# Kernel optimization log

Hardware: AMD Instinct MI355X
Metric: run time of the kernel (lower is better)

Reference implementation:

```python
"""Two-layer interleaved hybrid streaming-encoder trunk (chunk-causal, CHUNK = 64).

Layer i uses token mixer (i mod 2): layer 0 = multi-scale retention (RetNet,
chunkwise-recurrent form), layer 1 = Mamba-2 SSD mixer (grouped B/C, causal
depthwise conv, SiLU gate, chunked scan). Every layer is followed by a dense
squared-ReLU MLP. Every sub-layer uses sandwich RMSNorm:
    h = h + RMSNorm_post(sublayer(RMSNorm_pre(h))).

Inputs : x (BATCH, SEQ, D_MODEL) float32 plus per-layer parameters (stacked on a
         leading layer axis per parameter family).
Output : (BATCH, SEQ, D_MODEL).
"""
import math
import jax, jax.numpy as jnp
from jax import lax

D_MODEL = 2048
BATCH = 2
SEQ = 8192
DEPTH = 2

CHUNK = 64
N_MIXERS = 2
N_RET_LAYERS = (DEPTH + 1) // 2
N_SSD_LAYERS = DEPTH // 2
RMS_EPS = 1e-6

RET_HEAD_DK = 256
RET_HEADS = D_MODEL // RET_HEAD_DK
RET_QK = RET_HEADS * RET_HEAD_DK
RET_HEAD_DV = 2 * RET_HEAD_DK
RET_V = RET_HEADS * RET_HEAD_DV
RET_IN = 2 * RET_QK + 2 * RET_V
ROPE_BASE = 10000.0
GN_EPS = 1e-5

SSD_EXPAND = 2
SSD_D_INNER = SSD_EXPAND * D_MODEL
SSD_HEADDIM = 64
SSD_HEADS = SSD_D_INNER // SSD_HEADDIM
SSD_GROUPS = 8
SSD_HEADS_PER_GROUP = SSD_HEADS // SSD_GROUPS
SSD_STATE = 128
SSD_CONV_W = 4
SSD_CONV_DIM = SSD_D_INNER + 2 * SSD_GROUPS * SSD_STATE
SSD_IN = SSD_D_INNER + SSD_CONV_DIM + SSD_HEADS
SSD_NORM_GROUPS = SSD_GROUPS

D_FF = 4 * D_MODEL


def rms_norm(x, w):
    xf = x.astype(jnp.float32)
    y = xf * lax.rsqrt(jnp.mean(xf * xf, axis=-1, keepdims=True) + RMS_EPS)
    return (y * w.astype(jnp.float32)).astype(x.dtype)


def to_chunks(t):
    b, s = t.shape[:2]
    return jnp.moveaxis(t.reshape(b, s // CHUNK, CHUNK, *t.shape[2:]), 1, 0)


def from_chunks(t):
    t = jnp.moveaxis(t, 0, 1)
    return t.reshape(t.shape[0], t.shape[1] * t.shape[2], *t.shape[3:])


def rotary(t, pos):
    half = t.shape[-1] // 2
    inv_freq = ROPE_BASE ** (-jnp.arange(half, dtype=jnp.float32) / half)
    ang = pos.astype(jnp.float32)[:, None] * inv_freq[None, :]
    cos = jnp.cos(ang)[None, :, None, :]
    sin = jnp.sin(ang)[None, :, None, :]
    t1, t2 = t[..., :half], t[..., half:]
    return jnp.concatenate([t1 * cos - t2 * sin, t1 * sin + t2 * cos], axis=-1)


def retention_mixer(u, w_in, gn_w, w_out):
    """Multi-scale retention, chunkwise-recurrent, chunk-causal.
    Within a chunk: decay gamma^|n-m| (whole chunk visible); across chunks the
    standard RetNet recurrence R_i = gamma^B R_{i-1} + K^T (V * zeta)."""
    b, s, _ = u.shape
    f32 = jnp.float32
    proj = u @ w_in
    q, k, v, g = jnp.split(proj, [RET_QK, 2 * RET_QK, 2 * RET_QK + RET_V], axis=-1)
    pos = jnp.arange(s)
    q = rotary(q.astype(f32).reshape(b, s, RET_HEADS, RET_HEAD_DK), pos)
    k = rotary(k.astype(f32).reshape(b, s, RET_HEADS, RET_HEAD_DK), pos) * (RET_HEAD_DK ** -0.5)
    v = v.astype(f32).reshape(b, s, RET_HEADS, RET_HEAD_DV)

    log_gamma = jnp.log1p(-jnp.exp2(-5.0 - jnp.arange(RET_HEADS, dtype=f32)))
    idx = jnp.arange(CHUNK, dtype=f32)
    dist = jnp.abs(idx[:, None] - idx[None, :])
    dmat = jnp.exp(dist[None] * log_gamma[:, None, None])
    xi = jnp.exp((idx[:, None] + 1.0) * log_gamma[None, :])
    zeta = jnp.exp((CHUNK - 1.0 - idx)[:, None] * log_gamma[None, :])
    chunk_decay = jnp.exp(CHUNK * log_gamma)

    def step(state, inp):
        qc, kc, vc = inp
        scores = jnp.einsum('blhd,bmhd->bhlm', qc, kc) * dmat[None]
        inner = jnp.einsum('bhlm,bmhv->blhv', scores, vc)
        cross = jnp.einsum('blhd,bhdv->blhv', qc, state) * xi[None, :, :, None]
        state = state * chunk_decay[None, :, None, None] + jnp.einsum(
            'bmhd,bmhv->bhdv', kc * zeta[None, :, :, None], vc)
        return state, inner + cross

    state0 = jnp.zeros((b, RET_HEADS, RET_HEAD_DK, RET_HEAD_DV), f32)
    _, o = lax.scan(step, state0, (to_chunks(q), to_chunks(k), to_chunks(v)))
    o = from_chunks(o)
    mu = jnp.mean(o, axis=-1, keepdims=True)
    var = jnp.mean(jnp.square(o - mu), axis=-1, keepdims=True)
    o = ((o - mu) * lax.rsqrt(var + GN_EPS)).reshape(b, s, RET_V) * gn_w.astype(f32)
    y = jax.nn.silu(g.astype(f32)) * o
    return y.astype(u.dtype) @ w_out


def causal_depthwise_conv(t, w, bias):
    s = t.shape[1]
    width = w.shape[0]
    tp = jnp.pad(t, ((0, 0), (width - 1, 0), (0, 0)))
    out = bias[None, None, :]
    for tap in range(width):
        out = out + tp[:, tap:tap + s, :] * w[tap][None, None, :]
    return out


def ssd_mixer(u, w_in, conv_w, conv_b, dt_bias, a_log, d_skip, norm_w, w_out):
    """Mamba-2 SSD mixer with grouped B/C, chunked scan over CHUNK-frame chunks."""
    b, s, _ = u.shape
    f32 = jnp.float32
    G, R, P, N = SSD_GROUPS, SSD_HEADS_PER_GROUP, SSD_HEADDIM, SSD_STATE
    proj = u @ w_in
    z, xbc, dt = jnp.split(proj, [SSD_D_INNER, SSD_D_INNER + SSD_CONV_DIM], axis=-1)
    xbc = jax.nn.silu(causal_depthwise_conv(xbc, conv_w, conv_b))
    xs, bm, cm = jnp.split(xbc, [SSD_D_INNER, SSD_D_INNER + G * N], axis=-1)
    xs = xs.astype(f32).reshape(b, s, G, R, P)
    bm = bm.astype(f32).reshape(b, s, G, N)
    cm = cm.astype(f32).reshape(b, s, G, N)
    dt = jax.nn.softplus(dt.astype(f32) + dt_bias.astype(f32)).reshape(b, s, G, R)
    a = -jnp.exp(a_log.astype(f32)).reshape(G, R)
    da = dt * a[None, None]
    xdt = xs * dt[..., None]
    tril = jnp.tril(jnp.ones((CHUNK, CHUNK), dtype=bool))

    def step(state, inp):
        xc, ac, bc, cc = inp
        acum = jnp.cumsum(ac, axis=1)
        seg = acum[:, :, None] - acum[:, None, :]
        lmat = jnp.exp(jnp.where(tril[None, :, :, None, None], seg, -jnp.inf))
        cb = jnp.einsum('blgn,bsgn->blsg', cc, bc)
        y_diag = jnp.einsum('blsgr,bsgrp->blgrp', cb[..., None] * lmat, xc)
        y_off = jnp.einsum('blgn,bgrpn->blgrp', cc, state) * jnp.exp(acum)[..., None]
        decay_to_end = jnp.exp(acum[:, -1:] - acum)
        state = state * jnp.exp(acum[:, -1])[..., None, None] + jnp.einsum(
            'bsgn,bsgrp->bgrpn', bc, xc * decay_to_end[..., None])
        return state, y_diag + y_off

    state0 = jnp.zeros((b, G, R, P, N), f32)
    _, ys = lax.scan(step, state0, (to_chunks(xdt), to_chunks(da), to_chunks(bm), to_chunks(cm)))
    y = from_chunks(ys) + d_skip.astype(f32).reshape(G, R)[None, None, :, :, None] * xs
    y = y.reshape(b, s, SSD_D_INNER) * jax.nn.silu(z.astype(f32))
    yg = y.reshape(b, s, SSD_NORM_GROUPS, SSD_D_INNER // SSD_NORM_GROUPS)
    yg = yg * lax.rsqrt(jnp.mean(yg * yg, axis=-1, keepdims=True) + RMS_EPS)
    y = yg.reshape(b, s, SSD_D_INNER) * norm_w.astype(f32)
    return y.astype(u.dtype) @ w_out


def sq_relu_mlp(u, w_up, w_down):
    h = jax.nn.relu(u @ w_up)
    return (h * h) @ w_down


def setup_inputs(seed: int = 0) -> dict:
    key = jax.random.key(seed)
    ks = jax.random.split(key, 20)
    f32 = jnp.float32

    def nrm(k, shape, scale):
        return jax.random.normal(k, shape, f32) * scale

    def gain(k, shape):
        return 1.0 + 0.05 * jax.random.normal(k, shape, f32)

    x = jax.random.normal(ks[0], (BATCH, SEQ, D_MODEL), f32)
    norm_mix_pre = gain(ks[1], (DEPTH, D_MODEL))
    norm_mix_post = gain(ks[2], (DEPTH, D_MODEL))
    norm_ffn_pre = gain(ks[3], (DEPTH, D_MODEL))
    norm_ffn_post = gain(ks[4], (DEPTH, D_MODEL))

    ret_w_in = nrm(ks[5], (N_RET_LAYERS, D_MODEL, RET_IN), D_MODEL ** -0.5)
    ret_gn_w = gain(ks[6], (N_RET_LAYERS, RET_V))
    ret_w_out = nrm(ks[7], (N_RET_LAYERS, RET_V, D_MODEL), RET_V ** -0.5)

    ssd_w_in = nrm(ks[8], (N_SSD_LAYERS, D_MODEL, SSD_IN), D_MODEL ** -0.5)
    ssd_conv_w = nrm(ks[9], (N_SSD_LAYERS, SSD_CONV_W, SSD_CONV_DIM), SSD_CONV_W ** -0.5)
    ssd_conv_b = nrm(ks[10], (N_SSD_LAYERS, SSD_CONV_DIM), 0.02)
    dt0 = jnp.exp(jax.random.uniform(ks[11], (N_SSD_LAYERS, SSD_HEADS), f32,
                                     math.log(1e-3), math.log(1e-1)))
    ssd_dt_bias = dt0 + jnp.log(-jnp.expm1(-dt0))
    ssd_a_log = jnp.log(jax.random.uniform(ks[12], (N_SSD_LAYERS, SSD_HEADS), f32, 1.0, 16.0))
    ssd_d = gain(ks[13], (N_SSD_LAYERS, SSD_HEADS))
    ssd_norm_w = gain(ks[14], (N_SSD_LAYERS, SSD_D_INNER))
    ssd_w_out = nrm(ks[15], (N_SSD_LAYERS, SSD_D_INNER, D_MODEL), SSD_D_INNER ** -0.5)

    mlp_w_up = nrm(ks[16], (DEPTH, D_MODEL, D_FF), D_MODEL ** -0.5)
    mlp_w_down = nrm(ks[17], (DEPTH, D_FF, D_MODEL), D_FF ** -0.5)

    return {"x": x,
            "norm_mix_pre": norm_mix_pre, "norm_mix_post": norm_mix_post,
            "norm_ffn_pre": norm_ffn_pre, "norm_ffn_post": norm_ffn_post,
            "ret_w_in": ret_w_in, "ret_gn_w": ret_gn_w, "ret_w_out": ret_w_out,
            "ssd_w_in": ssd_w_in, "ssd_conv_w": ssd_conv_w, "ssd_conv_b": ssd_conv_b,
            "ssd_dt_bias": ssd_dt_bias, "ssd_a_log": ssd_a_log, "ssd_d": ssd_d,
            "ssd_norm_w": ssd_norm_w, "ssd_w_out": ssd_w_out,
            "mlp_w_up": mlp_w_up, "mlp_w_down": mlp_w_down}


def reference(x, norm_mix_pre, norm_mix_post, norm_ffn_pre, norm_ffn_post,
              ret_w_in, ret_gn_w, ret_w_out,
              ssd_w_in, ssd_conv_w, ssd_conv_b, ssd_dt_bias, ssd_a_log, ssd_d,
              ssd_norm_w, ssd_w_out, mlp_w_up, mlp_w_down):
    h = x
    for i in range(DEPTH):
        j = i // N_MIXERS
        u = rms_norm(h, norm_mix_pre[i])
        if i % N_MIXERS == 0:
            m = retention_mixer(u, ret_w_in[j], ret_gn_w[j], ret_w_out[j])
        else:
            m = ssd_mixer(u, ssd_w_in[j], ssd_conv_w[j], ssd_conv_b[j], ssd_dt_bias[j],
                          ssd_a_log[j], ssd_d[j], ssd_norm_w[j], ssd_w_out[j])
        h = h + rms_norm(m, norm_mix_post[i])
        u = rms_norm(h, norm_ffn_pre[i])
        h = h + rms_norm(sq_relu_mlp(u, mlp_w_up[i], mlp_w_down[i]), norm_ffn_post[i])
    return h
```

## Files before the change

### kernel.hip

```cpp
#include <hip/hip_runtime.h>
#include <hip/hip_cooperative_groups.h>
#include <cstdio>
namespace cg = cooperative_groups;

#define LAS __attribute__((address_space(3)))
typedef unsigned short bf16_t;
typedef short bf16x8 __attribute__((ext_vector_type(8)));
typedef short s16x4 __attribute__((ext_vector_type(4)));
typedef float f32x4 __attribute__((ext_vector_type(4)));
typedef float f32x2 __attribute__((ext_vector_type(2)));
typedef unsigned u32x4 __attribute__((ext_vector_type(4)));
typedef unsigned u32x2 __attribute__((ext_vector_type(2)));

constexpr int T = 16384, DM = 2048, SEQ = 8192;
constexpr int RIN = 12288;
constexpr int SIN = 10304, SINP = 10496;
constexpr int DFF = 8192;
constexpr int NTHREADS = 512;
constexpr int LDS_STAGE = 131072;
constexpr int LDS_BYTES = LDS_STAGE + 16;

constexpr size_t OFF_WA = 0;
constexpr size_t OFF_WB = 50331648;
constexpr size_t OFF_ACT = OFF_WB + 33554432;
constexpr size_t ACT_BYTES = 402653184;
constexpr size_t HID_BYTES = 268435456;
constexpr size_t OFF_R2 = OFF_ACT + ACT_BYTES;
constexpr size_t R2_BYTES = 134217728;
constexpr size_t OFF_ROT = OFF_R2 + 67108864;
constexpr size_t OFF_HALO = OFF_R2 + 67108864;
constexpr size_t OFF_DTV = OFF_R2 + 67108864 + 16777216;
constexpr size_t OFF_BAR = OFF_R2 + 100663296;
constexpr size_t WS_END = OFF_R2 + R2_BYTES;

__device__ __forceinline__ unsigned f2bf(float f) { unsigned u = __float_as_uint(f); return (u + 0x7fffu + ((u >> 16) & 1u)) >> 16; }
__device__ __forceinline__ unsigned pk2(float lo, float hi) { return f2bf(lo) | (f2bf(hi) << 16); }
__device__ __forceinline__ float bflo(unsigned w) { return __uint_as_float(w << 16); }
__device__ __forceinline__ float bfhi(unsigned w) { return __uint_as_float(w & 0xffff0000u); }
__device__ __forceinline__ float bf2f(bf16_t b) { return __uint_as_float(((unsigned)b) << 16); }
__device__ __forceinline__ unsigned cvt_pk_bf16(float lo, float hi) { unsigned r; asm volatile("v_cvt_pk_bf16_f32 %0, %1, %2" : "=v"(r) : "v"(lo), "v"(hi)); return r; }
__device__ __forceinline__ float wave_sum(float v) {
#pragma unroll
    for (int o = 32; o >= 1; o >>= 1) v += __shfl_xor(v, o);
    return v;
}
__device__ __forceinline__ int otid() { int t = threadIdx.x; asm volatile("" : "+v"(t)); return t; }
__device__ __forceinline__ float silu(float x) { return x / (1.0f + __expf(-x)); }

__device__ __forceinline__ bf16x8 tr_frag(LAS unsigned char* img, int rs, int kbase, int n0, int lane) {
    const int g = lane >> 4, q = (lane & 15) >> 2, p = lane & 3;
    LAS unsigned char* a0 = img + (kbase + 8 * g + q) * rs + (n0 + 4 * p) * 2;
    s16x4 a = __builtin_amdgcn_ds_read_tr16_b64_v4i16((LAS s16x4*)a0);
    s16x4 b = __builtin_amdgcn_ds_read_tr16_b64_v4i16((LAS s16x4*)(a0 + 4 * rs));
    bf16x8 r = {a[0], a[1], a[2], a[3], b[0], b[1], b[2], b[3]};
    return r;
}

namespace pg8 {
constexpr int BM = 256, BK = 64, HALF = 128, HTB = HALF * BK * 2, STAGE_BYTES = 8 * HTB, NXCD = 8, WGM = 8;
__device__ __forceinline__ int lds_byte(int r, int c) { const int st = (r >> 4) * 2 + (c >> 5), rr = r & 15, cc = c & 31, ob = rr * 64 + cc * 2; return st * 1024 + (ob ^ (((ob >> 9) & 1) << 5)); }
__device__ __forceinline__ void stage_rc(int b, int& R, int& C) { const int st = b / 1024, sb = b % 1024, swz = sb ^ (((sb >> 9) & 1) << 5); R = (st >> 1) * 16 + swz / 64; C = (st & 1) * 32 + (swz % 64) / 2; }
__device__ __forceinline__ int perm32(int rho) { const int n = rho >> 4, i = rho & 15; return 8 * (i >> 2) + 4 * n + (i & 3); }
struct Unit { int pm, pn; };
struct Gemm { const bf16_t* A; const bf16_t* Bt; int M, N, K, lda; int kind; void* out; int ldc; const float* rot; };
struct StaticOrder {
    int nM, nN, nwg, G, c;
    __device__ void init(int M, int N, int G_, int c_) { nM = M / BM; nN = N / BM; nwg = nM * nN; G = G_; c = c_; }
    __device__ bool next(int i, Unit& u) const {
        const long L = (long)i * G + c; if (L >= nwg) return false;
        int wgid = (int)L; { const int q = nwg / NXCD, r = nwg % NXCD, xcd = wgid % NXCD, off = wgid / NXCD; wgid = (xcd < r ? xcd * (q + 1) : r * (q + 1) + (xcd - r) * q) + off; }
        const int nig = WGM * nN, gid = wgid / nig, fm = gid * WGM, gsz = (nM - fm) < WGM ? (nM - fm) : WGM;
        u.pm = fm + ((wgid % nig) % gsz); u.pn = (wgid % nig) / gsz; return true;
    }
};

template <int KIND> __device__ __forceinline__ void epilogue(const Gemm& g, const f32x4 (&acc)[2][2][4][2], const Unit& u, int wr, int wc, int fr, int fq) {
    if constexpr (KIND == 0) {
        float* C = (float*)g.out; const int ldc = g.ldc;
        const int row0 = u.pm * BM + wr * 64 + fr, col0 = u.pn * BM + wc * 32 + 4 * fq;
#pragma unroll
        for (int ai = 0; ai < 2; ++ai)
#pragma unroll
            for (int m = 0; m < 4; ++m) { float* rowp = C + (size_t)(row0 + ai * HALF + m * 16) * ldc + col0;
#pragma unroll
                for (int bj = 0; bj < 2; ++bj)
#pragma unroll
                    for (int n = 0; n < 2; ++n) *(f32x4*)(rowp + bj * HALF + n * 16) = acc[ai][bj][m][n]; }
    } else {
        bf16_t* O = (bf16_t*)g.out; const int ldc = g.ldc;
        const int row0 = u.pm * BM + wr * 64 + fr, col0 = u.pn * BM + wc * 32 + 8 * fq;
        const bool isrot = (KIND == 3) && (u.pn < 16);
        const float sc = (u.pn >= 8) ? 0.0625f : 1.0f;
        constexpr bool relu2 = (KIND == 2);
#pragma unroll
        for (int ai = 0; ai < 2; ++ai)
#pragma unroll
            for (int m = 0; m < 4; ++m) {
                const int row = row0 + ai * HALF + m * 16;
                bf16_t* rowp = O + (size_t)row * ldc + col0;
                const int pos = row & (SEQ - 1);
#pragma unroll
                for (int bj = 0; bj < 2; ++bj) {
                    f32x4 v0 = acc[ai][bj][m][0], v1 = acc[ai][bj][m][1];
                    if (relu2) {
#pragma unroll
                        for (int j = 0; j < 4; ++j) { const float a = fmaxf(v0[j], 0.f), b = fmaxf(v1[j], 0.f); v0[j] = a * a; v1[j] = b * b; }
                    }
                    if (isrot) {
                        const float* rp = g.rot + ((size_t)pos * 128 + 64 * bj + 16 * wc + 4 * fq) * 2;
                        const f32x4 c0 = *(const f32x4*)rp, c1 = *(const f32x4*)(rp + 4);
                        f32x4 r0, r1;
                        r0[0] = v0[0] * c0[0] - v0[1] * c0[1]; r0[1] = v0[0] * c0[1] + v0[1] * c0[0];
                        r0[2] = v0[2] * c0[2] - v0[3] * c0[3]; r0[3] = v0[2] * c0[3] + v0[3] * c0[2];
                        r1[0] = v1[0] * c1[0] - v1[1] * c1[1]; r1[1] = v1[0] * c1[1] + v1[1] * c1[0];
                        r1[2] = v1[2] * c1[2] - v1[3] * c1[3]; r1[3] = v1[2] * c1[3] + v1[3] * c1[2];
                        v0 = r0 * sc; v1 = r1 * sc;
                    }
                    u32x4 w; w.x = cvt_pk_bf16(v0[0], v0[1]); w.y = cvt_pk_bf16(v0[2], v0[3]); w.z = cvt_pk_bf16(v1[0], v1[1]); w.w = cvt_pk_bf16(v1[2], v1[3]);
                    *(u32x4*)(rowp + bj * HALF) = w;
                }
            }
    }
}

template <int KIND> __device__ __forceinline__ void gemm_phase(LAS unsigned char* lds, const Gemm g, const StaticOrder& S) {
    const int tid = otid(), wid = __builtin_amdgcn_readfirstlane(tid >> 6), lane = tid & 63, wr = wid >> 2, wc = wid & 3, fr = lane & 15, fq = lane >> 4;
    const int K = g.K, nt = K / BK, lda = g.lda;
    constexpr bool perm = KIND != 0;
    unsigned voffA[2], voffB[2];
#pragma unroll
    for (int i = 0; i < 2; ++i) { int R, C; stage_rc(tid * 16 + i * 8192, R, C); const int Rb = perm ? ((R & ~31) + perm32(R & 31)) : R;
        voffA[i] = (unsigned)(R * lda + C) * 2u; voffB[i] = (unsigned)(Rb * K + C) * 2u; }
    const size_t kstep = (size_t)(BK * 2);
    const size_t hstepA = (size_t)HALF * lda * 2, hstepB = (size_t)HALF * K * 2;
    const size_t tstepA = 2 * hstepA, tstepB = 2 * hstepB;
    const unsigned ldsw = (unsigned)wid * 1024u;
    const int aoff = lds_byte(wr * 64 + fr, fq * 8), boff = lds_byte(wc * 32 + fr, fq * 8);
#define PG8_SA(b, h) (((b) * 2 + (h)) * HTB)
#define PG8_SB(b, h) ((4 + (b) * 2 + (h)) * HTB)
#define PG8_STAGE(bufoff, gbase, voff) do { _Pragma("unroll") for (int _i = 0; _i < 2; ++_i) \
        __builtin_amdgcn_global_load_lds((const unsigned*)((const char*)(gbase) + (voff)[_i]), (LAS unsigned*)(lds + (bufoff) + ldsw + _i * 8192), 16, 0, 0); } while (0)
#define PG8_LDA(dst, b, h) do { _Pragma("unroll") for (int m = 0; m < 4; ++m) _Pragma("unroll") for (int k = 0; k < 2; ++k) dst[m][k] = *(const LAS bf16x8*)(lds + PG8_SA(b, h) + aoff + m * 2048 + k * 1024); } while (0)
#define PG8_LDB(dst, b, h) do { _Pragma("unroll") for (int n = 0; n < 2; ++n) _Pragma("unroll") for (int k = 0; k < 2; ++k) dst[n][k] = *(const LAS bf16x8*)(lds + PG8_SB(b, h) + boff + n * 2048 + k * 1024); } while (0)
#define PG8_MMA(ai, bj, At, Bt) do { __builtin_amdgcn_s_setprio(1); _Pragma("unroll") for (int m = 0; m < 4; ++m) _Pragma("unroll") for (int n = 0; n < 2; ++n) _Pragma("unroll") for (int k = 0; k < 2; ++k) \
        acc[ai][bj][m][n] = __builtin_amdgcn_mfma_f32_16x16x32_bf16(Bt[n][k], At[m][k], acc[ai][bj][m][n], 0, 0, 0); __builtin_amdgcn_s_setprio(0); } while (0)
#define PG8_WAIT_V(n) asm volatile("s_waitcnt vmcnt(" #n ")" ::: "memory")
#define PG8_WAIT_L(n) asm volatile("s_waitcnt lgkmcnt(" #n ")" ::: "memory")
#define PG8_BAR __builtin_amdgcn_s_barrier()
#define PG8_SCHED __builtin_amdgcn_sched_barrier(0)
    Unit cur, nxt; int ui = 0;
    if (!S.next(0, cur)) return;
    f32x4 acc[2][2][4][2];
#pragma unroll
    for (int a = 0; a < 2; ++a)
#pragma unroll
        for (int b = 0; b < 2; ++b)
#pragma unroll
            for (int m = 0; m < 4; ++m)
#pragma unroll
                for (int n = 0; n < 2; ++n) acc[a][b][m][n] = (f32x4){0.f, 0.f, 0.f, 0.f};
    bf16x8 At[4][2], B0[2][2], B1[2][2];
    const char* cA = (const char*)g.A + (size_t)cur.pm * tstepA; const char* cB = (const char*)g.Bt + (size_t)cur.pn * tstepB;
    PG8_STAGE(PG8_SB(0, 0), cB, voffB); PG8_STAGE(PG8_SA(0, 0), cA, voffA); PG8_STAGE(PG8_SB(0, 1), cB + hstepB, voffB); PG8_STAGE(PG8_SA(0, 1), cA + hstepA, voffA);
    if (wr == 1) PG8_BAR;
    PG8_WAIT_V(4); PG8_BAR;
    PG8_STAGE(PG8_SB(1, 0), cB + kstep, voffB); PG8_STAGE(PG8_SA(1, 0), cA + kstep, voffA); PG8_STAGE(PG8_SB(1, 1), cB + hstepB + kstep, voffB);
    PG8_WAIT_V(6); PG8_BAR;
    for (;;) {
        const bool has_next = S.next(ui + 1, nxt);
        const char* nA = has_next ? (const char*)g.A + (size_t)nxt.pm * tstepA : cA; const char* nB = has_next ? (const char*)g.Bt + (size_t)nxt.pn * tstepB : cB;
        for (int t = 0; t < nt; t += 2) {
            const bool last = (t == nt - 2);
            const char* a1 = cA + (size_t)(t + 1) * kstep;
            const char* a2 = last ? nA : cA + (size_t)(t + 2) * kstep; const char* b2 = last ? nB : cB + (size_t)(t + 2) * kstep;
            const char* a3 = a2 + kstep; const char* b3 = b2 + kstep;
            PG8_LDB(B0, 0, 0); PG8_SCHED; PG8_LDA(At, 0, 0); PG8_STAGE(PG8_SA(1, 1), a1 + hstepA, voffA);
            PG8_WAIT_L(8); PG8_BAR; PG8_WAIT_L(0); PG8_MMA(0, 0, At, B0); PG8_BAR; PG8_SCHED;
            PG8_LDB(B1, 0, 1); PG8_STAGE(PG8_SB(0, 0), b2, voffB);
            PG8_BAR; PG8_WAIT_L(0); PG8_MMA(0, 1, At, B1); PG8_BAR;
            PG8_LDA(At, 0, 1); PG8_STAGE(PG8_SA(0, 0), a2, voffA);
            PG8_BAR; PG8_WAIT_L(0); PG8_MMA(1, 0, At, B0); PG8_BAR; PG8_SCHED;
            PG8_STAGE(PG8_SB(0, 1), b2 + hstepB, voffB);
            PG8_WAIT_V(6); PG8_BAR; PG8_MMA(1, 1, At, B1); PG8_BAR;
            PG8_LDB(B0, 1, 0); PG8_SCHED; PG8_LDA(At, 1, 0); PG8_STAGE(PG8_SA(0, 1), a2 + hstepA, voffA);
            PG8_WAIT_L(8); PG8_BAR; PG8_WAIT_L(0); PG8_MMA(0, 0, At, B0); PG8_BAR; PG8_SCHED;
            PG8_LDB(B1, 1, 1); PG8_STAGE(PG8_SB(1, 0), b3, voffB);
            PG8_BAR; PG8_WAIT_L(0); PG8_MMA(0, 1, At, B1); PG8_BAR;
            PG8_LDA(At, 1, 1); PG8_STAGE(PG8_SA(1, 0), a3, voffA);
            PG8_BAR; PG8_WAIT_L(0); PG8_MMA(1, 0, At, B0); PG8_BAR; PG8_SCHED;
            PG8_STAGE(PG8_SB(1, 1), b3 + hstepB, voffB);
            PG8_WAIT_V(6); PG8_BAR; PG8_MMA(1, 1, At, B1); PG8_BAR;
        }
        epilogue<KIND>(g, acc, cur, wr, wc, fr, fq);
        if (!has_next) break;
#pragma unroll
        for (int a = 0; a < 2; ++a)
#pragma unroll
            for (int b = 0; b < 2; ++b)
#pragma unroll
                for (int m = 0; m < 4; ++m)
#pragma unroll
                    for (int n = 0; n < 2; ++n) acc[a][b][m][n] = (f32x4){0.f, 0.f, 0.f, 0.f};
        cur = nxt; cA = nA; cB = nB; ++ui;
    }
    PG8_WAIT_V(0);
    if (wr == 0) PG8_BAR;
    PG8_BAR;
#undef PG8_SA
#undef PG8_SB
#undef PG8_STAGE
#undef PG8_LDA
#undef PG8_LDB
#undef PG8_MMA
#undef PG8_WAIT_V
#undef PG8_WAIT_L
#undef PG8_BAR
#undef PG8_SCHED
}
}

struct ConvDesc { const float* src; bf16_t* dst; int K, Nsrc, Ndst, permq; };
__device__ __forceinline__ void convert_w(const ConvDesc& c, LAS unsigned char* lds, int wg, int G) {
    const int tid = otid();
    constexpr int RS = 144;
    const int nnt = c.Ndst / 128, ntile = (c.K / 64) * nnt;
    const int c4 = tid & 31, kq = tid >> 5;
    f32x4 r[4];
#define CW_LOAD(u_) do { const int nt_ = (u_) % nnt, kt_ = (u_) / nnt; const int col_ = nt_ * 128 + c4 * 4; \
        const float* sp_ = c.src + (size_t)(kt_ * 64 + kq * 4) * c.Nsrc + col_; const bool ok_ = col_ < c.Nsrc; \
        _Pragma("unroll") for (int i_ = 0; i_ < 4; ++i_) r[i_] = ok_ ? *(const f32x4*)(sp_ + (size_t)i_ * c.Nsrc) : (f32x4){0.f, 0.f, 0.f, 0.f}; } while (0)
    int u = wg;
    if (u < ntile) CW_LOAD(u);
    while (u < ntile) {
#pragma unroll
        for (int e = 0; e < 4; ++e) { u32x2 w; w.x = pk2(r[0][e], r[1][e]); w.y = pk2(r[2][e], r[3][e]); *(LAS u32x2*)(lds + (c4 * 4 + e) * RS + kq * 8) = w; }
        const int un = u + G;
        if (un < ntile) CW_LOAD(un);
        __syncthreads();
        {
            const int nt = u % nnt, kt = u / nnt, n0 = nt * 128;
            const bool pm = c.permq && n0 < 4096;
#pragma unroll
            for (int i = 0; i < 2; ++i) { const int idx = i * 512 + tid, row = idx >> 3, kb = idx & 7;
                const u32x4 v = *(const LAS u32x4*)(lds + row * RS + kb * 16);
                const int drow = pm ? ((n0 & ~255) + 2 * row + ((n0 >> 7) & 1)) : (n0 + row);
                *(u32x4*)(c.dst + (size_t)drow * c.K + kt * 64 + kb * 8) = v; }
        }
        __syncthreads();
        u = un;
    }
#undef CW_LOAD
}

struct NormDesc { int mode; const void* m; const float* hres; float* hout; const float* wpost; const float* wpre; bf16_t* ub; };
__device__ __forceinline__ void norm_pass(const NormDesc& d, int wg, int G) {
    const int tid_ = otid(); const int wave = tid_ >> 6, lane = tid_ & 63;
    for (int row = wg * 8 + wave; row < T; row += G * 8) {
        const size_t ro = (size_t)row * DM;
        float v[4][8]; float ss = 0.f;
        if (d.mode == 0) {
#pragma unroll
            for (int i = 0; i < 4; ++i) { const int c = (i * 64 + lane) * 8; const f32x4 a = *(const f32x4*)((const float*)d.m + ro + c), b = *(const f32x4*)((const float*)d.m + ro + c + 4);
#pragma unroll
                for (int e = 0; e < 4; ++e) { v[i][e] = a[e]; v[i][4 + e] = b[e]; } }
        } else {
#pragma unroll
            for (int i = 0; i < 4; ++i) { const int c = (i * 64 + lane) * 8; const u32x4 a = *(const u32x4*)((const bf16_t*)d.m + ro + c);
                v[i][0] = bflo(a.x); v[i][1] = bfhi(a.x); v[i][2] = bflo(a.y); v[i][3] = bfhi(a.y); v[i][4] = bflo(a.z); v[i][5] = bfhi(a.z); v[i][6] = bflo(a.w); v[i][7] = bfhi(a.w); }
        }
#pragma unroll
        for (int i = 0; i < 4; ++i)
#pragma unroll
            for (int e = 0; e < 8; ++e) ss += v[i][e] * v[i][e];
        ss = wave_sum(ss);
        const float r = rsqrtf(ss * (1.0f / DM) + 1e-6f);
        float r2 = r;
        if (d.mode != 0) {
            float s2 = 0.f;
#pragma unroll
            for (int i = 0; i < 4; ++i) { const int c = (i * 64 + lane) * 8;
                const f32x4 w0 = *(const f32x4*)(d.wpost + c), w1 = *(const f32x4*)(d.wpost + c + 4);
                const f32x4 h0 = *(const f32x4*)(d.hres + ro + c), h1 = *(const f32x4*)(d.hres + ro + c + 4);
                f32x4 o0, o1;
#pragma unroll
                for (int e = 0; e < 4; ++e) { o0[e] = h0[e] + v[i][e] * r * w0[e]; o1[e] = h1[e] + v[i][4 + e] * r * w1[e]; v[i][e] = o0[e]; v[i][4 + e] = o1[e]; s2 += o0[e] * o0[e] + o1[e] * o1[e]; }
                *(f32x4*)(d.hout + ro + c) = o0; *(f32x4*)(d.hout + ro + c + 4) = o1; }
            if (d.mode == 1) { s2 = wave_sum(s2); r2 = rsqrtf(s2 * (1.0f / DM) + 1e-6f); }
        }
        if (d.mode != 2) {
#pragma unroll
            for (int i = 0; i < 4; ++i) { const int c = (i * 64 + lane) * 8;
                const f32x4 w0 = *(const f32x4*)(d.wpre + c), w1 = *(const f32x4*)(d.wpre + c + 4);
                u32x4 o; o.x = pk2(v[i][0] * r2 * w0[0], v[i][1] * r2 * w0[1]); o.y = pk2(v[i][2] * r2 * w0[2], v[i][3] * r2 * w0[3]);
                o.z = pk2(v[i][4] * r2 * w1[0], v[i][5] * r2 * w1[1]); o.w = pk2(v[i][6] * r2 * w1[2], v[i][7] * r2 * w1[3]);
                *(u32x4*)(d.ub + ro + c) = o; }
        }
    }
}

__device__ __forceinline__ void rot_table(float* rot, int wg, int G) {
    for (int e = wg * NTHREADS + otid(); e < SEQ * 128; e += G * NTHREADS) {
        const int pos = e >> 7, jf = e & 127;
        const float inv = exp2f(-(float)jf * (13.287712379549449f / 128.0f));
        const float ang = (float)pos * inv;
        const double a = (double)ang; const double k = rint(a * 0.15915494309189535); const float rf = (float)(a - k * 6.283185307179586);
        f32x2 cs; cs.x = cosf(rf); cs.y = sinf(rf);
        *(f32x2*)(rot + 2 * (size_t)e) = cs;
    }
}

__device__ __forceinline__ void ret_scan(bf16_t* proj, LAS unsigned char* lds, int wg, int G) {
    const int tid = otid(), lane = tid & 63, wid = __builtin_amdgcn_readfirstlane(tid >> 6), fr = lane & 15, fq = lane >> 4;
    constexpr int QS = 528, VS = 80, PS = 144;
    LAS unsigned char* Qs = lds; LAS unsigned char* Ks = lds + 33792; LAS unsigned char* Vs = lds + 67584; LAS unsigned char* Vz = lds + 72704;
    LAS unsigned char* Ps = lds + 77824; LAS unsigned char* St = lds + 87040;
    const int lm = wid >> 1, c2 = wid & 1;
    for (int unit = wg; unit < 256; unit += G) {
        const int xc = unit & 7, ii = unit >> 3, bh = xc * 2 + (ii >> 4), vs = ii & 15, b = bh >> 3, h = bh & 7;
        const float lg = log1pf(-exp2f(-5.0f - (float)h));
        float dm[2][4], xi[4];
#pragma unroll
        for (int j = 0; j < 4; ++j) { const int l = lm * 16 + fq * 4 + j; xi[j] = expf((float)(l + 1) * lg);
#pragma unroll
            for (int t = 0; t < 2; ++t) { const int m = (c2 * 2 + t) * 16 + fr; const int dd = l > m ? l - m : m - l; dm[t][j] = expf((float)dd * lg); } }
        const float cdecay = expf(64.0f * lg);
        const int vrow = (tid & 255) >> 2, vch = tid & 3;
        const float zeta = expf((float)(63 - vrow) * lg);
        f32x4 accS[2][2];
#pragma unroll
        for (int a = 0; a < 2; ++a)
#pragma unroll
            for (int c = 0; c < 2; ++c) accS[a][c] = (f32x4){0.f, 0.f, 0.f, 0.f};
        for (int i = tid; i < 16896 / 4; i += NTHREADS) ((LAS unsigned*)St)[i] = 0u;
        const bf16_t* qb = proj + (size_t)(b * SEQ) * RIN + h * 256;
        const bf16_t* kb = qb + 2048;
        bf16_t* vb = proj + (size_t)(b * SEQ) * RIN + 4096 + h * 512 + vs * 32;
        u32x4 rq[4], rk[4], rv;
#pragma unroll
        for (int i = 0; i < 4; ++i) { const int idx = i * 512 + tid, row = idx >> 5, ch = idx & 31; rq[i] = *(const u32x4*)(qb + (size_t)row * RIN + ch * 8); rk[i] = *(const u32x4*)(kb + (size_t)row * RIN + ch * 8); }
        rv = (u32x4){0u, 0u, 0u, 0u};
        if (tid < 256) rv = *(const u32x4*)(vb + (size_t)vrow * RIN + vch * 8);
        for (int c = 0; c < 128; ++c) {
#pragma unroll
            for (int i = 0; i < 4; ++i) { const int idx = i * 512 + tid, row = idx >> 5, ch = idx & 31; *(LAS u32x4*)(Qs + row * QS + ch * 16) = rq[i]; *(LAS u32x4*)(Ks + row * QS + ch * 16) = rk[i]; }
            if (tid < 256) {
                *(LAS u32x4*)(Vs + vrow * VS + vch * 16) = rv;
                u32x4 z; z.x = pk2(bflo(rv.x) * zeta, bfhi(rv.x) * zeta); z.y = pk2(bflo(rv.y) * zeta, bfhi(rv.y) * zeta);
                z.z = pk2(bflo(rv.z) * zeta, bfhi(rv.z) * zeta); z.w = pk2(bflo(rv.w) * zeta, bfhi(rv.w) * zeta);
                *(LAS u32x4*)(Vz + vrow * VS + vch * 16) = z;
            }
            __syncthreads();
            if (c + 1 < 128) {
                const size_t ro = (size_t)(c + 1) * 64 * RIN;
#pragma unroll
                for (int i = 0; i < 4; ++i) { const int idx = i * 512 + tid, row = idx >> 5, ch = idx & 31; rq[i] = *(const u32x4*)(qb + ro + (size_t)row * RIN + ch * 8); rk[i] = *(const u32x4*)(kb + ro + (size_t)row * RIN + ch * 8); }
                if (tid < 256) rv = *(const u32x4*)(vb + ro + (size_t)vrow * RIN + vch * 8);
            }
            f32x4 aP0 = {0.f, 0.f, 0.f, 0.f}, aP1 = {0.f, 0.f, 0.f, 0.f}, aX = {0.f, 0.f, 0.f, 0.f};
#pragma unroll
            for (int ks = 0; ks < 8; ++ks) {
                const bf16x8 a = *(const LAS bf16x8*)(Qs + (lm * 16 + fr) * QS + ks * 64 + fq * 16);
                const bf16x8 b0 = *(const LAS bf16x8*)(Ks + ((c2 * 2 + 0) * 16 + fr) * QS + ks * 64 + fq * 16);
                const bf16x8 b1 = *(const LAS bf16x8*)(Ks + ((c2 * 2 + 1) * 16 + fr) * QS + ks * 64 + fq * 16);
                const bf16x8 bs = *(const LAS bf16x8*)(St + (c2 * 16 + fr) * QS + ks * 64 + fq * 16);
                aP0 = __builtin_amdgcn_mfma_f32_16x16x32_bf16(a, b0, aP0, 0, 0, 0);
                aP1 = __builtin_amdgcn_mfma_f32_16x16x32_bf16(a, b1, aP1, 0, 0, 0);
                aX = __builtin_amdgcn_mfma_f32_16x16x32_bf16(a, bs, aX, 0, 0, 0);
            }
#pragma unroll
            for (int j = 0; j < 4; ++j) { const int l = lm * 16 + fq * 4 + j;
                *(LAS bf16_t*)(Ps + l * PS + ((c2 * 2 + 0) * 16 + fr) * 2) = (bf16_t)f2bf(aP0[j] * dm[0][j]);
                *(LAS bf16_t*)(Ps + l * PS + ((c2 * 2 + 1) * 16 + fr) * 2) = (bf16_t)f2bf(aP1[j] * dm[1][j]); }
            __syncthreads();
            f32x4 aI = {0.f, 0.f, 0.f, 0.f};
#pragma unroll
            for (int ks = 0; ks < 2; ++ks) {
                const bf16x8 a = *(const LAS bf16x8*)(Ps + (lm * 16 + fr) * PS + ks * 64 + fq * 16);
                const bf16x8 bv = tr_frag(Vs, VS, ks * 32, c2 * 16, lane);
                aI = __builtin_amdgcn_mfma_f32_16x16x32_bf16(a, bv, aI, 0, 0, 0);
            }
            {
                bf16_t* ob = vb + (size_t)(c * 64) * RIN + c2 * 16 + fr;
#pragma unroll
                for (int j = 0; j < 4; ++j) { const int l = lm * 16 + fq * 4 + j; ob[(size_t)l * RIN] = (bf16_t)f2bf(aI[j] + aX[j] * xi[j]); }
            }
#pragma unroll
            for (int a = 0; a < 2; ++a)
#pragma unroll
                for (int cc = 0; cc < 2; ++cc) accS[a][cc] *= cdecay;
#pragma unroll
            for (int ks = 0; ks < 2; ++ks) {
                const bf16x8 ad0 = tr_frag(Ks, QS, ks * 32, (wid * 2 + 0) * 16, lane);
                const bf16x8 ad1 = tr_frag(Ks, QS, ks * 32, (wid * 2 + 1) * 16, lane);
                const bf16x8 bv0 = tr_frag(Vz, VS, ks * 32, 0, lane);
                const bf16x8 bv1 = tr_frag(Vz, VS, ks * 32, 16, lane);
                accS[0][0] = __builtin_amdgcn_mfma_f32_16x16x32_bf16(ad0, bv0, accS[0][0], 0, 0, 0);
                accS[0][1] = __builtin_amdgcn_mfma_f32_16x16x32_bf16(ad0, bv1, accS[0][1], 0, 0, 0);
                accS[1][0] = __builtin_amdgcn_mfma_f32_16x16x32_bf16(ad1, bv0, accS[1][0], 0, 0, 0);
                accS[1][1] = __builtin_amdgcn_mfma_f32_16x16x32_bf16(ad1, bv1, accS[1][1], 0, 0, 0);
            }
#pragma unroll
            for (int a = 0; a < 2; ++a)
#pragma unroll
                for (int cc = 0; cc < 2; ++cc) {
                    u32x2 w; w.x = pk2(accS[a][cc][0], accS[a][cc][1]); w.y = pk2(accS[a][cc][2], accS[a][cc][3]);
                    *(LAS u32x2*)(St + (cc * 16 + fr) * QS + ((wid * 2 + a) * 16 + fq * 4) * 2) = w;
                }
            __syncthreads();
        }
    }
}

__device__ __forceinline__ void ret_gn(bf16_t* proj, const float* gnw, int wg, int G) {
    const int tid_ = otid(); const int wave = tid_ >> 6, lane = tid_ & 63;
    for (int pair = wg * 8 + wave; pair < T * 8; pair += G * 8) {
        const int t = pair >> 3, h = pair & 7;
        bf16_t* op = proj + (size_t)t * RIN + 4096 + h * 512 + lane * 8;
        bf16_t* gp = op + 4096;
        const u32x4 ov = *(const u32x4*)op, gv = *(const u32x4*)gp;
        float o[8] = {bflo(ov.x), bfhi(ov.x), bflo(ov.y), bfhi(ov.y), bflo(ov.z), bfhi(ov.z), bflo(ov.w), bfhi(ov.w)};
        float g[8] = {bflo(gv.x), bfhi(gv.x), bflo(gv.y), bfhi(gv.y), bflo(gv.z), bfhi(gv.z), bflo(gv.w), bfhi(gv.w)};
        float s = 0.f;
#pragma unroll
        for (int e = 0; e < 8; ++e) s += o[e];
        const float mu = wave_sum(s) * (1.0f / 512.0f);
        float q = 0.f;
#pragma unroll
        for (int e = 0; e < 8; ++e) { o[e] -= mu; q += o[e] * o[e]; }
        const float rstd = rsqrtf(wave_sum(q) * (1.0f / 512.0f) + 1e-5f);
        const f32x4 w0 = *(const f32x4*)(gnw + h * 512 + lane * 8), w1 = *(const f32x4*)(gnw + h * 512 + lane * 8 + 4);
        float y[8];
#pragma unroll
        for (int e = 0; e < 8; ++e) y[e] = silu(g[e]) * (o[e] * rstd) * (e < 4 ? w0[e & 3] : w1[e & 3]);
        u32x4 w; w.x = pk2(y[0], y[1]); w.y = pk2(y[2], y[3]); w.z = pk2(y[4], y[5]); w.w = pk2(y[6], y[7]);
        *(u32x4*)gp = w;
    }
}

__device__ __forceinline__ void ssd_pre(const bf16_t* proj, bf16_t* halo, float* dtv, const float* dt_bias, int wg, int G) {
    const int gt = wg * NTHREADS + otid(), gs = G * NTHREADS;
    for (int e = gt; e < 256 * 3 * 768; e += gs) {
        const int oc = e % 768, r = (e / 768) % 3, ck = e / (768 * 3);
        const u32x4 v = *(const u32x4*)(proj + (size_t)(ck * 64 + 61 + r) * SINP + 4096 + oc * 8);
        *(u32x4*)(halo + ((size_t)ck * 3 + r) * 6144 + oc * 8) = v;
    }
    for (int e = gt; e < T * 64; e += gs) {
        const int t = e >> 6, hd = e & 63;
        const float x = bf2f(proj[(size_t)t * SINP + 10240 + hd]) + dt_bias[hd];
        dtv[e] = x > 20.f ? x : log1pf(expf(x));
    }
}
__device__ __forceinline__ void ssd_conv(bf16_t* proj, const bf16_t* halo, const float* cw, const float* cb, int wg, int G) {
    const int gt = wg * NTHREADS + otid(), gs = G * NTHREADS;
    for (int e = gt; e < 256 * 768; e += gs) {
        const int oc = e % 768, ck = e / 768, col = oc * 8;
        float w[4][8], bias[8];
#pragma unroll
        for (int tp = 0; tp < 4; ++tp) { const f32x4 a = *(const f32x4*)(cw + tp * 6144 + col), b = *(const f32x4*)(cw + tp * 6144 + col + 4);
#pragma unroll
            for (int i = 0; i < 4; ++i) { w[tp][i] = a[i]; w[tp][4 + i] = b[i]; } }
        { const f32x4 a = *(const f32x4*)(cb + col), b = *(const f32x4*)(cb + col + 4);
#pragma unroll
            for (int i = 0; i < 4; ++i) { bias[i] = a[i]; bias[4 + i] = b[i]; } }
        float p3[8], p2[8], p1[8];
        if ((ck & 127) == 0) {
#pragma unroll
            for (int i = 0; i < 8; ++i) { p3[i] = 0.f; p2[i] = 0.f; p1[i] = 0.f; }
        } else {
            const bf16_t* hp = halo + ((size_t)(ck - 1) * 3) * 6144 + col;
            const u32x4 a = *(const u32x4*)hp, b = *(const u32x4*)(hp + 6144), c = *(const u32x4*)(hp + 2 * 6144);
            p3[0] = bflo(a.x); p3[1] = bfhi(a.x); p3[2] = bflo(a.y); p3[3] = bfhi(a.y); p3[4] = bflo(a.z); p3[5] = bfhi(a.z); p3[6] = bflo(a.w); p3[7] = bfhi(a.w);
            p2[0] = bflo(b.x); p2[1] = bfhi(b.x); p2[2] = bflo(b.y); p2[3] = bfhi(b.y); p2[4] = bflo(b.z); p2[5] = bfhi(b.z); p2[6] = bflo(b.w); p2[7] = bfhi(b.w);
            p1[0] = bflo(c.x); p1[1] = bfhi(c.x); p1[2] = bflo(c.y); p1[3] = bfhi(c.y); p1[4] = bflo(c.z); p1[5] = bfhi(c.z); p1[6] = bflo(c.w); p1[7] = bfhi(c.w);
        }
        bf16_t* rp = proj + (size_t)(ck * 64) * SINP + 4096 + col;
        for (int r = 0; r < 64; ++r) {
            const u32x4 xv = *(const u32x4*)(rp + (size_t)r * SINP);
            float x[8] = {bflo(xv.x), bfhi(xv.x), bflo(xv.y), bfhi(xv.y), bflo(xv.z), bfhi(xv.z), bflo(xv.w), bfhi(xv.w)};
            float y[8];
#pragma unroll
            for (int i = 0; i < 8; ++i) { const float s = bias[i] + w[0][i] * p3[i] + w[1][i] * p2[i] + w[2][i] * p1[i] + w[3][i] * x[i]; y[i] = silu(s); p3[i] = p2[i]; p2[i] = p1[i]; p1[i] = x[i]; }
            u32x4 o; o.x = pk2(y[0], y[1]); o.y = pk2(y[2], y[3]); o.z = pk2(y[4], y[5]); o.w = pk2(y[6], y[7]);
            *(u32x4*)(rp + (size_t)r * SINP) = o;
        }
    }
}

__device__ __forceinline__ void ssd_scan(bf16_t* proj, const float* dtv, const float* a_log, const float* d_skip, LAS unsigned char* lds, int wg, int G) {
    const int tid = otid(), lane = tid & 63, wid = __builtin_amdgcn_readfirstlane(tid >> 6), fr = lane & 15, fq = lane >> 4;
    constexpr int CS = 272, XS = 80, WS = 144;
    LAS unsigned char* Cs = lds; LAS unsigned char* Bs = lds + 17408; LAS unsigned char* Xs = lds + 34816; LAS unsigned char* Xw = lds + 39936; LAS unsigned char* Zs = lds + 45056;
    LAS unsigned char* Ws = lds + 50176; LAS unsigned char* Sts = lds + 59392; LAS float* acum = (LAS float*)(lds + 68096); LAS float* dts = (LAS float*)(lds + 68352);
    const int lm = wid >> 1, c2 = wid & 1;
    for (int unit = wg; unit < 256; unit += G) {
        const int grp = unit & 7, ii = unit >> 3, b = ii >> 4, hd = grp * 8 + ((ii & 15) >> 1), ph = ii & 1;
        const float an = -expf(a_log[hd]), dsk = d_skip[hd];
        f32x4 accT[2];
        accT[0] = (f32x4){0.f, 0.f, 0.f, 0.f}; accT[1] = (f32x4){0.f, 0.f, 0.f, 0.f};
        for (int i = tid; i < 8704 / 4; i += NTHREADS) ((LAS unsigned*)Sts)[i] = 0u;
        const bf16_t* base = proj + (size_t)(b * SEQ) * SINP;
        const bf16_t* bb = base + 8192 + grp * 128;
        const bf16_t* cbp = base + 9216 + grp * 128;
        bf16_t* xb = (bf16_t*)base + 4096 + hd * 64 + ph * 32;
        const bf16_t* zb = base + hd * 64 + ph * 32;
        const float* dtp = dtv + (size_t)(b * SEQ) * 64 + hd;
        const int xrow = (tid & 255) >> 2, xch = tid & 3;
        u32x4 rc[2], rb[2], rxz; float rdt = 0.f;
#pragma unroll
        for (int i = 0; i < 2; ++i) { const int idx = i * 512 + tid, row = idx >> 4, ch = idx & 15; rc[i] = *(const u32x4*)(cbp + (size_t)row * SINP + ch * 8); rb[i] = *(const u32x4*)(bb + (size_t)row * SINP + ch * 8); }
        rxz = *(const u32x4*)((tid < 256 ? (const bf16_t*)xb : zb) + (size_t)xrow * SINP + xch * 8);
        if (wid == 0) rdt = dtp[(size_t)lane * 64];
        for (int c = 0; c < 128; ++c) {
#pragma unroll
            for (int i = 0; i < 2; ++i) { const int idx = i * 512 + tid, row = idx >> 4, ch = idx & 15; *(LAS u32x4*)(Cs + row * CS + ch * 16) = rc[i]; *(LAS u32x4*)(Bs + row * CS + ch * 16) = rb[i]; }
            *(LAS u32x4*)((tid < 256 ? Xs : Zs) + xrow * XS + xch * 16) = rxz;
            if (wid == 0) {
                float s = rdt * an;
#pragma unroll
                for (int o = 1; o < 64; o <<= 1) { const float tt = __shfl_up(s, o); if (lane >= o) s += tt; }
                acum[lane] = s; dts[lane] = rdt;
            }
            __syncthreads();
            if (c + 1 < 128) {
                const size_t ro = (size_t)(c + 1) * 64 * SINP;
#pragma unroll
                for (int i = 0; i < 2; ++i) { const int idx = i * 512 + tid, row = idx >> 4, ch = idx & 15; rc[i] = *(const u32x4*)(cbp + ro + (size_t)row * SINP + ch * 8); rb[i] = *(const u32x4*)(bb + ro + (size_t)row * SINP + ch * 8); }
                rxz = *(const u32x4*)((tid < 256 ? (const bf16_t*)xb : zb) + ro + (size_t)xrow * SINP + xch * 8);
                if (wid == 0) rdt = dtp[((size_t)(c + 1) * 64 + lane) * 64];
            }
            const float atot = acum[63];
            float al[4], as_[2], ds_[2];
#pragma unroll
            for (int j = 0; j < 4; ++j) al[j] = acum[lm * 16 + fq * 4 + j];
#pragma unroll
            for (int t = 0; t < 2; ++t) { as_[t] = acum[(c2 * 2 + t) * 16 + fr]; ds_[t] = dts[(c2 * 2 + t) * 16 + fr]; }
            if (tid < 256) {
                const float f = dts[xrow] * expf(atot - acum[xrow]);
                const u32x4 xv = *(const LAS u32x4*)(Xs + xrow * XS + xch * 16);
                u32x4 z; z.x = pk2(bflo(xv.x) * f, bfhi(xv.x) * f); z.y = pk2(bflo(xv.y) * f, bfhi(xv.y) * f); z.z = pk2(bflo(xv.z) * f, bfhi(xv.z) * f); z.w = pk2(bflo(xv.w) * f, bfhi(xv.w) * f);
                *(LAS u32x4*)(Xw + xrow * XS + xch * 16) = z;
            }
            f32x4 aW0 = {0.f, 0.f, 0.f, 0.f}, aW1 = {0.f, 0.f, 0.f, 0.f}, aY = {0.f, 0.f, 0.f, 0.f};
#pragma unroll
            for (int ks = 0; ks < 4; ++ks) {
                const bf16x8 a = *(const LAS bf16x8*)(Cs + (lm * 16 + fr) * CS + ks * 64 + fq * 16);
                const bf16x8 b0 = *(const LAS bf16x8*)(Bs + ((c2 * 2 + 0) * 16 + fr) * CS + ks * 64 + fq * 16);
                const bf16x8 b1 = *(const LAS bf16x8*)(Bs + ((c2 * 2 + 1) * 16 + fr) * CS + ks * 64 + fq * 16);
                const bf16x8 bs = *(const LAS bf16x8*)(Sts + (c2 * 16 + fr) * CS + ks * 64 + fq * 16);
                aW0 = __builtin_amdgcn_mfma_f32_16x16x32_bf16(a, b0, aW0, 0, 0, 0);
                aW1 = __builtin_amdgcn_mfma_f32_16x16x32_bf16(a, b1, aW1, 0, 0, 0);
                aY = __builtin_amdgcn_mfma_f32_16x16x32_bf16(a, bs, aY, 0, 0, 0);
            }
#pragma unroll
            for (int j = 0; j < 4; ++j) { const int l = lm * 16 + fq * 4 + j;
                const int s0 = (c2 * 2 + 0) * 16 + fr, s1 = (c2 * 2 + 1) * 16 + fr;
                const float w0 = (l >= s0) ? aW0[j] * expf(al[j] - as_[0]) * ds_[0] : 0.f;
                const float w1 = (l >= s1) ? aW1[j] * expf(al[j] - as_[1]) * ds_[1] : 0.f;
                *(LAS bf16_t*)(Ws + l * WS + s0 * 2) = (bf16_t)f2bf(w0);
                *(LAS bf16_t*)(Ws + l * WS + s1 * 2) = (bf16_t)f2bf(w1); }
            __syncthreads();
            f32x4 aD = {0.f, 0.f, 0.f, 0.f};
#pragma unroll
            for (int ks = 0; ks < 2; ++ks) {
                const bf16x8 a = *(const LAS bf16x8*)(Ws + (lm * 16 + fr) * WS + ks * 64 + fq * 16);
                const bf16x8 bx = tr_frag(Xs, XS, ks * 32, c2 * 16, lane);
                aD = __builtin_amdgcn_mfma_f32_16x16x32_bf16(a, bx, aD, 0, 0, 0);
            }
            {
                const int pc = c2 * 16 + fr;
                bf16_t* ob = xb + (size_t)(c * 64) * SINP + pc;
#pragma unroll
                for (int j = 0; j < 4; ++j) { const int l = lm * 16 + fq * 4 + j;
                    const float xv = bf2f(*(const LAS bf16_t*)(Xs + l * XS + pc * 2)), zv = bf2f(*(const LAS bf16_t*)(Zs + l * XS + pc * 2));
                    const float y = aD[j] + aY[j] * expf(al[j]) + dsk * xv;
                    ob[(size_t)l * SINP] = (bf16_t)f2bf(y * silu(zv)); }
            }
            const float sdec = expf(atot);
            accT[0] *= sdec; accT[1] *= sdec;
#pragma unroll
            for (int ks = 0; ks < 2; ++ks) {
                const bf16x8 an_ = tr_frag(Bs, CS, ks * 32, wid * 16, lane);
                const bf16x8 bp0 = tr_frag(Xw, XS, ks * 32, 0, lane);
                const bf16x8 bp1 = tr_frag(Xw, XS, ks * 32, 16, lane);
                accT[0] = __builtin_amdgcn_mfma_f32_16x16x32_bf16(an_, bp0, accT[0], 0, 0, 0);
                accT[1] = __builtin_amdgcn_mfma_f32_16x16x32_bf16(an_, bp1, accT[1], 0, 0, 0);
            }
#pragma unroll
            for (int pi = 0; pi < 2; ++pi) {
                u32x2 w; w.x = pk2(accT[pi][0], accT[pi][1]); w.y = pk2(accT[pi][2], accT[pi][3]);
                *(LAS u32x2*)(Sts + (pi * 16 + fr) * CS + (wid * 16 + fq * 4) * 2) = w;
            }
            __syncthreads();
        }
    }
}

__device__ __forceinline__ void ssd_norm(bf16_t* proj, const float* nw, int wg, int G) {
    const int tid_ = otid(); const int wave = tid_ >> 6, lane = tid_ & 63;
    for (int pair = wg * 8 + wave; pair < T * 8; pair += G * 8) {
        const int t = pair >> 3, gr = pair & 7;
        bf16_t* yp = proj + (size_t)t * SINP + 4096 + gr * 512 + lane * 8;
        const u32x4 yv = *(const u32x4*)yp;
        float y[8] = {bflo(yv.x), bfhi(yv.x), bflo(yv.y), bfhi(yv.y), bflo(yv.z), bfhi(yv.z), bflo(yv.w), bfhi(yv.w)};
        float q = 0.f;
#pragma unroll
        for (int e = 0; e < 8; ++e) q += y[e] * y[e];
        const float r = rsqrtf(wave_sum(q) * (1.0f / 512.0f) + 1e-6f);
        const f32x4 w0 = *(const f32x4*)(nw + gr * 512 + lane * 8), w1 = *(const f32x4*)(nw + gr * 512 + lane * 8 + 4);
        u32x4 w; w.x = pk2(y[0] * r * w0[0], y[1] * r * w0[1]); w.y = pk2(y[2] * r * w0[2], y[3] * r * w0[3]);
        w.z = pk2(y[4] * r * w1[0], y[5] * r * w1[1]); w.w = pk2(y[6] * r * w1[2], y[7] * r * w1[3]);
        *(u32x4*)yp = w;
    }
}


#define XB_TMO      128
#define XB_XCNT(j)  (256  + 64 * (j))
#define XB_XSUB(j)  (1280 + 64 * (j))
#define XB_XGEN(j)  (2304 + 64 * (j))
#define XB_TOP      3328
#define XB_TOPGEN   3392
#define XCD_BAR_WORDS 3456
#define XB_SPIN_CAP (1u << 18)
__device__ __forceinline__ unsigned xb_ld(unsigned* p)              { return __hip_atomic_load(p, __ATOMIC_RELAXED, __HIP_MEMORY_SCOPE_AGENT); }
__device__ __forceinline__ unsigned xb_add(unsigned* p, unsigned v) { return __hip_atomic_fetch_add(p, v, __ATOMIC_RELAXED, __HIP_MEMORY_SCOPE_AGENT); }
__device__ __forceinline__ unsigned xb_xcc_id() { return (unsigned)__builtin_amdgcn_s_getreg((3 << 11) | 20) & 0xFu; }
#define XB_SPIN(cond, bar) do { unsigned _sp = 0; while (cond) { __builtin_amdgcn_s_sleep(1); \
    if ((++_sp & 255u) == 0u) { if (xb_ld(&(bar)[XB_TMO])) break; if (_sp > XB_SPIN_CAP) { atomicAdd(&(bar)[XB_TMO], 1u); break; } } } } while (0)
struct XcdBarrier { unsigned* bar; unsigned x; volatile LAS unsigned* st; };
__device__ __forceinline__ XcdBarrier xcd_barrier_post(unsigned* bar, volatile LAS unsigned* st) {
    XcdBarrier b; b.bar = bar; b.x = xb_xcc_id(); b.st = st;
    if (threadIdx.x == 0) (void)xb_add(&bar[XB_XCNT(b.x)], 1u);
    return b;
}
__device__ __forceinline__ void xcd_barrier_complete(unsigned* bar, unsigned x, unsigned& nloc, unsigned& nx) {
    const unsigned G = gridDim.x * gridDim.y * gridDim.z;
    unsigned sum, cnt, mine, sp = 0u;
    for (;;) {
        sum = 0u; cnt = 0u; mine = 0u;
#pragma unroll
        for (unsigned j = 0; j < 16; ++j) { const unsigned c = xb_ld(&bar[XB_XCNT(j)]); sum += c; cnt += (c > 0u) ? 1u : 0u; mine = (j == x) ? c : mine; }
        if (sum == G) break;
        __builtin_amdgcn_s_sleep(1);
        if ((++sp & 255u) == 0u) { if (xb_ld(&bar[XB_TMO])) break; if (sp > XB_SPIN_CAP) { atomicAdd(&bar[XB_TMO], 1u); break; } }
    }
    nloc = mine > 0u ? mine : 1u; nx = cnt > 0u ? cnt : 1u;
}
__device__ __forceinline__ void xcd_barrier(const XcdBarrier& b) {
    asm volatile("s_waitcnt vmcnt(0)" ::: "memory");
    __syncthreads();
    if (threadIdx.x == 0) {
        unsigned* bar = b.bar;
        __builtin_amdgcn_s_waitcnt(0);
        unsigned nloc = b.st[0], nx = b.st[1];
        if (nloc == 0u) { xcd_barrier_complete(bar, b.x, nloc, nx); b.st[0] = nloc; b.st[1] = nx; }
        const unsigned old = xb_add(&bar[XB_XSUB(b.x)], 1u);
        const unsigned gen = old / nloc;
        if (old + 1u == (gen + 1u) * nloc) {
            __builtin_amdgcn_fence(__ATOMIC_RELEASE, "agent");
            asm volatile("s_waitcnt vmcnt(0)" ::: "memory");
            const unsigned og = xb_add(&bar[XB_TOP], 1u);
            const unsigned tg = og / nx;
            if (og + 1u == (tg + 1u) * nx) xb_add(&bar[XB_TOPGEN], 1u);
            else XB_SPIN(xb_ld(&bar[XB_TOPGEN]) == tg, bar);
            __builtin_amdgcn_fence(__ATOMIC_ACQUIRE, "agent");
            xb_add(&bar[XB_XGEN(b.x)], 1u);
            asm volatile("s_waitcnt vmcnt(0)" ::: "memory");
        } else {
            XB_SPIN(xb_ld(&bar[XB_XGEN(b.x)]) == gen, bar);
            __builtin_amdgcn_fence(__ATOMIC_ACQUIRE, "agent");
            asm volatile("s_waitcnt vmcnt(0)" ::: "memory");
        }
    }
    __syncthreads();
}

struct Params {
    const float* x; const float* nmp; const float* nmq; const float* nfp; const float* nfq;
    const float* ret_w_in; const float* ret_gn_w; const float* ret_w_out;
    const float* ssd_w_in; const float* conv_w; const float* conv_b; const float* dt_bias; const float* a_log; const float* d_skip; const float* ssd_norm_w; const float* ssd_w_out;
    const float* w_up; const float* w_down;
    float* out; unsigned char* ws;
};


__global__ void __launch_bounds__(NTHREADS, 2) mega(Params p) {
    extern __shared__ __attribute__((aligned(16))) unsigned char lds_raw[];
    LAS unsigned char* lds = (LAS unsigned char*)lds_raw;
    cg::grid_group grid = cg::this_grid();
    const int G = gridDim.x, wg = blockIdx.x;
    bf16_t* WA = (bf16_t*)(p.ws + OFF_WA); bf16_t* WB = (bf16_t*)(p.ws + OFF_WB);
    bf16_t* ACT = (bf16_t*)(p.ws + OFF_ACT); bf16_t* U_ACT = (bf16_t*)(p.ws + OFF_ACT + HID_BYTES); bf16_t* F_ACT = (bf16_t*)(p.ws + OFF_ACT + HID_BYTES);
    bf16_t* U_R2 = (bf16_t*)(p.ws + OFF_R2); bf16_t* MF_R2 = (bf16_t*)(p.ws + OFF_R2);
    float* ROT = (float*)(p.ws + OFF_ROT); bf16_t* HALO = (bf16_t*)(p.ws + OFF_HALO); float* DTV = (float*)(p.ws + OFF_DTV);

#define GEMM(KIND, ...) do { const pg8::Gemm gd = pg8::Gemm{__VA_ARGS__}; pg8::StaticOrder S; S.init(gd.M, gd.N, G, wg); pg8::gemm_phase<KIND>(lds, gd, S); GSYNC(); } while (0)
    unsigned* barw = (unsigned*)(p.ws + OFF_BAR);
    volatile LAS unsigned* bst = (volatile LAS unsigned*)(lds + LDS_STAGE);
    if (wg == 0) for (int i = threadIdx.x; i < XCD_BAR_WORDS; i += NTHREADS) barw[i] = 0u;
    if (threadIdx.x < 2) bst[threadIdx.x] = 0u;
    norm_pass(NormDesc{0, p.x, nullptr, nullptr, nullptr, p.nmp, U_R2}, wg, G);
    convert_w(ConvDesc{p.ret_w_in, WA, 2048, RIN, RIN, 1}, lds, wg, G);
    convert_w(ConvDesc{p.ret_w_out, WB, 4096, 2048, 2048, 0}, lds, wg, G);
    rot_table(ROT, wg, G);
    grid.sync();
    const XcdBarrier xb = xcd_barrier_post(barw, bst);
#define GSYNC() xcd_barrier(xb)
    GEMM(3, U_R2, WA, T, RIN, 2048, 2048, 3, ACT, RIN, ROT);
    ret_scan(ACT, lds, wg, G); GSYNC();
    ret_gn(ACT, p.ret_gn_w, wg, G); GSYNC();
    GEMM(1, ACT + 8192, WB, T, 2048, 4096, RIN, 1, MF_R2, 2048, nullptr);
    norm_pass(NormDesc{1, MF_R2, p.x, p.out, p.nmq, p.nfp, U_ACT}, wg, G);
    convert_w(ConvDesc{p.w_up, WA, 2048, DFF, DFF, 0}, lds, wg, G);
    convert_w(ConvDesc{p.w_down, WB, DFF, 2048, 2048, 0}, lds, wg, G);
    GSYNC();
    GEMM(2, U_ACT, WA, T, DFF, 2048, 2048, 2, ACT, DFF, nullptr);
    GEMM(1, ACT, WB, T, 2048, DFF, DFF, 1, F_ACT, 2048, nullptr);
    norm_pass(NormDesc{1, F_ACT, p.out, p.out, p.nfq, p.nmp + DM, U_R2}, wg, G);
    convert_w(ConvDesc{p.ssd_w_in, WA, 2048, SIN, SINP, 0}, lds, wg, G);
    convert_w(ConvDesc{p.ssd_w_out, WB, 4096, 2048, 2048, 0}, lds, wg, G);
    GSYNC();
    GEMM(1, U_R2, WA, T, SINP, 2048, 2048, 1, ACT, SINP, nullptr);
    ssd_pre(ACT, HALO, DTV, p.dt_bias, wg, G); GSYNC();
    ssd_conv(ACT, HALO, p.conv_w, p.conv_b, wg, G); GSYNC();
    ssd_scan(ACT, DTV, p.a_log, p.d_skip, lds, wg, G); GSYNC();
    ssd_norm(ACT, p.ssd_norm_w, wg, G); GSYNC();
    GEMM(1, ACT + 4096, WB, T, 2048, 4096, SINP, 1, MF_R2, 2048, nullptr);
    norm_pass(NormDesc{1, MF_R2, p.out, p.out, p.nmq + DM, p.nfp + DM, U_ACT}, wg, G);
    convert_w(ConvDesc{p.w_up + (size_t)2048 * DFF, WA, 2048, DFF, DFF, 0}, lds, wg, G);
    convert_w(ConvDesc{p.w_down + (size_t)DFF * 2048, WB, DFF, 2048, 2048, 0}, lds, wg, G);
    GSYNC();
    GEMM(2, U_ACT, WA, T, DFF, 2048, 2048, 2, ACT, DFF, nullptr);
    GEMM(1, ACT, WB, T, 2048, DFF, DFF, 1, F_ACT, 2048, nullptr);
    norm_pass(NormDesc{2, F_ACT, p.out, p.out, p.nfq + DM, nullptr, nullptr}, wg, G);
#undef GEMM
#undef GSYNC
}

extern "C" void kernel_launch(void* const* d_in, const int* in_sizes, int n_in, void* d_out, int out_size, void* d_ws, size_t ws_size, hipStream_t stream) {
    static int grid_blocks = 0;
    if (!grid_blocks) {
        int dev = 0, cus = 0, per_cu = 0;
        hipGetDevice(&dev);
        hipDeviceGetAttribute(&cus, hipDeviceAttributeMultiprocessorCount, dev);
        hipFuncSetAttribute((const void*)mega, hipFuncAttributeMaxDynamicSharedMemorySize, LDS_BYTES);
        hipOccupancyMaxActiveBlocksPerMultiprocessor(&per_cu, (const void*)mega, NTHREADS, LDS_BYTES);
        if (per_cu < 1) per_cu = 1;
        grid_blocks = cus * per_cu;
        if (ws_size < WS_END) { fprintf(stderr, "kernel_launch: workspace too small: %zu < %zu\n", ws_size, (size_t)WS_END); grid_blocks = -1; }
    }
    if (grid_blocks < 0) return;
    Params p{};
    p.x = (const float*)d_in[0]; p.nmp = (const float*)d_in[1]; p.nmq = (const float*)d_in[2]; p.nfp = (const float*)d_in[3]; p.nfq = (const float*)d_in[4];
    p.ret_w_in = (const float*)d_in[5]; p.ret_gn_w = (const float*)d_in[6]; p.ret_w_out = (const float*)d_in[7];
    p.ssd_w_in = (const float*)d_in[8]; p.conv_w = (const float*)d_in[9]; p.conv_b = (const float*)d_in[10]; p.dt_bias = (const float*)d_in[11];
    p.a_log = (const float*)d_in[12]; p.d_skip = (const float*)d_in[13]; p.ssd_norm_w = (const float*)d_in[14]; p.ssd_w_out = (const float*)d_in[15];
    p.w_up = (const float*)d_in[16]; p.w_down = (const float*)d_in[17];
    p.out = (float*)d_out; p.ws = (unsigned char*)d_ws;
    void* args[] = {&p};
    hipError_t e = hipLaunchCooperativeKernel((const void*)mega, dim3(grid_blocks), dim3(NTHREADS), args, LDS_BYTES, stream);
    if (e != hipSuccess) fprintf(stderr, "cooperative launch failed: %s (grid %d)\n", hipGetErrorString(e), grid_blocks);
}
```

Measured before the change: 5.150 ms.

## Precompute intra-chunk scores, double-buffer scan state, store residual stream in bf16

Moves the intra-chunk QK^T decay matrix (retention) and C·B^T matrix (SSD) out of the serial chunk scans into separate fully parallel phases written to global memory. The scans then only stream the precomputed tiles, with two-deep register prefetch and ping-pong state buffers, so one barrier per chunk is dropped. The SSD decay cumsum is computed in parallel in the pre-pass with a wave scan. __syncthreads is replaced by a lighter LDS-only barrier, and the residual stream between layers is kept in bf16 rather than fp32. That lowers traffic but loses residual precision, and adds extra global writes and reads for the score tiles.

```diff
diff --git a/kernel.hip b/kernel.hip
--- a/kernel.hip
+++ b/kernel.hip
@@ -30,6 +30,8 @@
 constexpr size_t OFF_ROT = OFF_R2 + 67108864;
 constexpr size_t OFF_HALO = OFF_R2 + 67108864;
 constexpr size_t OFF_DTV = OFF_R2 + 67108864 + 16777216;
+constexpr size_t OFF_ACV = OFF_DTV + 4194304;
+constexpr size_t OFF_CBG = OFF_R2;
 constexpr size_t OFF_BAR = OFF_R2 + 100663296;
 constexpr size_t WS_END = OFF_R2 + R2_BYTES;
 
@@ -45,6 +47,7 @@
     return v;
 }
 __device__ __forceinline__ int otid() { int t = threadIdx.x; asm volatile("" : "+v"(t)); return t; }
+#define LDS_BARRIER() do { asm volatile("s_waitcnt lgkmcnt(0)" ::: "memory"); __builtin_amdgcn_s_barrier(); asm volatile("" ::: "memory"); } while (0)
 __device__ __forceinline__ float silu(float x) { return x / (1.0f + __expf(-x)); }
 
 __device__ __forceinline__ bf16x8 tr_frag(LAS unsigned char* img, int rs, int kbase, int n0, int lane) {
@@ -236,7 +239,7 @@
         for (int e = 0; e < 4; ++e) { u32x2 w; w.x = pk2(r[0][e], r[1][e]); w.y = pk2(r[2][e], r[3][e]); *(LAS u32x2*)(lds + (c4 * 4 + e) * RS + kq * 8) = w; }
         const int un = u + G;
         if (un < ntile) CW_LOAD(un);
-        __syncthreads();
+        LDS_BARRIER();
         {
             const int nt = u % nnt, kt = u / nnt, n0 = nt * 128;
             const bool pm = c.permq && n0 < 4096;
@@ -246,13 +249,13 @@
                 const int drow = pm ? ((n0 & ~255) + 2 * row + ((n0 >> 7) & 1)) : (n0 + row);
                 *(u32x4*)(c.dst + (size_t)drow * c.K + kt * 64 + kb * 8) = v; }
         }
-        __syncthreads();
+        LDS_BARRIER();
         u = un;
     }
 #undef CW_LOAD
 }
 
-struct NormDesc { int mode; const void* m; const float* hres; float* hout; const float* wpost; const float* wpre; bf16_t* ub; };
+struct NormDesc { int mode; const void* m; const void* hres; void* hout; const float* wpost; const float* wpre; bf16_t* ub; int hin_bf16, hout_bf16; };
 __device__ __forceinline__ void norm_pass(const NormDesc& d, int wg, int G) {
     const int tid_ = otid(); const int wave = tid_ >> 6, lane = tid_ & 63;
     for (int row = wg * 8 + wave; row < T; row += G * 8) {
@@ -280,11 +283,14 @@
 #pragma unroll
             for (int i = 0; i < 4; ++i) { const int c = (i * 64 + lane) * 8;
                 const f32x4 w0 = *(const f32x4*)(d.wpost + c), w1 = *(const f32x4*)(d.wpost + c + 4);
-                const f32x4 h0 = *(const f32x4*)(d.hres + ro + c), h1 = *(const f32x4*)(d.hres + ro + c + 4);
+                f32x4 h0, h1;
+                if (d.hin_bf16) { const u32x4 hv = *(const u32x4*)((const bf16_t*)d.hres + ro + c); h0[0] = bflo(hv.x); h0[1] = bfhi(hv.x); h0[2] = bflo(hv.y); h0[3] = bfhi(hv.y); h1[0] = bflo(hv.z); h1[1] = bfhi(hv.z); h1[2] = bflo(hv.w); h1[3] = bfhi(hv.w); }
+                else { h0 = *(const f32x4*)((const float*)d.hres + ro + c); h1 = *(const f32x4*)((const float*)d.hres + ro + c + 4); }
                 f32x4 o0, o1;
 #pragma unroll
                 for (int e = 0; e < 4; ++e) { o0[e] = h0[e] + v[i][e] * r * w0[e]; o1[e] = h1[e] + v[i][4 + e] * r * w1[e]; v[i][e] = o0[e]; v[i][4 + e] = o1[e]; s2 += o0[e] * o0[e] + o1[e] * o1[e]; }
-                *(f32x4*)(d.hout + ro + c) = o0; *(f32x4*)(d.hout + ro + c + 4) = o1; }
+                if (d.hout_bf16) { u32x4 hw; hw.x = pk2(o0[0], o0[1]); hw.y = pk2(o0[2], o0[3]); hw.z = pk2(o1[0], o1[1]); hw.w = pk2(o1[2], o1[3]); *(u32x4*)((bf16_t*)d.hout + ro + c) = hw; }
+                else { *(f32x4*)((float*)d.hout + ro + c) = o0; *(f32x4*)((float*)d.hout + ro + c + 4) = o1; } }
             if (d.mode == 1) { s2 = wave_sum(s2); r2 = rsqrtf(s2 * (1.0f / DM) + 1e-6f); }
         }
         if (d.mode != 2) {
@@ -309,70 +315,110 @@
     }
 }
 
-__device__ __forceinline__ void ret_scan(bf16_t* proj, LAS unsigned char* lds, int wg, int G) {
+__device__ __forceinline__ void ret_pre(const bf16_t* proj, bf16_t* Pg, LAS unsigned char* lds, int wg, int G) {
+    const int tid = otid(), lane = tid & 63, wid = __builtin_amdgcn_readfirstlane(tid >> 6), fr = lane & 15, fq = lane >> 4;
+    constexpr int QS = 528;
+    LAS unsigned char* Qs = lds; LAS unsigned char* Ks = lds + 33792;
+    const int lm = wid >> 1, c2 = wid & 1;
+    u32x4 rq[4], rk[4];
+    int u = wg;
+    if (u < 2048) {
+        const bf16_t* qb = proj + (size_t)((u >> 3) * 64) * RIN + (u & 7) * 256;
+#pragma unroll
+        for (int i = 0; i < 4; ++i) { const int idx = i * 512 + tid, row = idx >> 5, ch = idx & 31; rq[i] = *(const u32x4*)(qb + (size_t)row * RIN + ch * 8); rk[i] = *(const u32x4*)(qb + 2048 + (size_t)row * RIN + ch * 8); }
+    }
+    for (; u < 2048; u += G) {
+        const int h = u & 7, t0 = (u >> 3) * 64;
+#pragma unroll
+        for (int i = 0; i < 4; ++i) { const int idx = i * 512 + tid, row = idx >> 5, ch = idx & 31; *(LAS u32x4*)(Qs + row * QS + ch * 16) = rq[i]; *(LAS u32x4*)(Ks + row * QS + ch * 16) = rk[i]; }
+        LDS_BARRIER();
+        const int un = u + G;
+        if (un < 2048) {
+            const bf16_t* qb = proj + (size_t)((un >> 3) * 64) * RIN + (un & 7) * 256;
+#pragma unroll
+            for (int i = 0; i < 4; ++i) { const int idx = i * 512 + tid, row = idx >> 5, ch = idx & 31; rq[i] = *(const u32x4*)(qb + (size_t)row * RIN + ch * 8); rk[i] = *(const u32x4*)(qb + 2048 + (size_t)row * RIN + ch * 8); }
+        }
+        const float lg = log1pf(-exp2f(-5.0f - (float)h));
+        f32x4 aP0 = {0.f, 0.f, 0.f, 0.f}, aP1 = {0.f, 0.f, 0.f, 0.f};
+#pragma unroll
+        for (int ks = 0; ks < 8; ++ks) {
+            const bf16x8 a = *(const LAS bf16x8*)(Qs + (lm * 16 + fr) * QS + ks * 64 + fq * 16);
+            const bf16x8 b0 = *(const LAS bf16x8*)(Ks + ((c2 * 2 + 0) * 16 + fr) * QS + ks * 64 + fq * 16);
+            const bf16x8 b1 = *(const LAS bf16x8*)(Ks + ((c2 * 2 + 1) * 16 + fr) * QS + ks * 64 + fq * 16);
+            aP0 = __builtin_amdgcn_mfma_f32_16x16x32_bf16(a, b0, aP0, 0, 0, 0);
+            aP1 = __builtin_amdgcn_mfma_f32_16x16x32_bf16(a, b1, aP1, 0, 0, 0);
+        }
+#pragma unroll
+        for (int j = 0; j < 4; ++j) { const int l = lm * 16 + fq * 4 + j;
+            const int m0 = (c2 * 2 + 0) * 16 + fr, m1 = m0 + 16;
+            const int d0 = l > m0 ? l - m0 : m0 - l, d1 = l > m1 ? l - m1 : m1 - l;
+            bf16_t* pp = Pg + ((size_t)(t0 + l) * 8 + h) * 64;
+            pp[m0] = (bf16_t)f2bf(aP0[j] * expf((float)d0 * lg));
+            pp[m1] = (bf16_t)f2bf(aP1[j] * expf((float)d1 * lg)); }
+        LDS_BARRIER();
+    }
+}
+
+__device__ __forceinline__ void ret_scan(bf16_t* proj, const bf16_t* Pg, LAS unsigned char* lds, int wg, int G) {
     const int tid = otid(), lane = tid & 63, wid = __builtin_amdgcn_readfirstlane(tid >> 6), fr = lane & 15, fq = lane >> 4;
     constexpr int QS = 528, VS = 80, PS = 144;
     LAS unsigned char* Qs = lds; LAS unsigned char* Ks = lds + 33792; LAS unsigned char* Vs = lds + 67584; LAS unsigned char* Vz = lds + 72704;
-    LAS unsigned char* Ps = lds + 77824; LAS unsigned char* St = lds + 87040;
+    LAS unsigned char* Ps = lds + 77824; LAS unsigned char* St0 = lds + 87040;
     const int lm = wid >> 1, c2 = wid & 1;
     for (int unit = wg; unit < 256; unit += G) {
         const int xc = unit & 7, ii = unit >> 3, bh = xc * 2 + (ii >> 4), vs = ii & 15, b = bh >> 3, h = bh & 7;
         const float lg = log1pf(-exp2f(-5.0f - (float)h));
-        float dm[2][4], xi[4];
-#pragma unroll
-        for (int j = 0; j < 4; ++j) { const int l = lm * 16 + fq * 4 + j; xi[j] = expf((float)(l + 1) * lg);
-#pragma unroll
-            for (int t = 0; t < 2; ++t) { const int m = (c2 * 2 + t) * 16 + fr; const int dd = l > m ? l - m : m - l; dm[t][j] = expf((float)dd * lg); } }
+        float xi[4];
+#pragma unroll
+        for (int j = 0; j < 4; ++j) { const int l = lm * 16 + fq * 4 + j; xi[j] = expf((float)(l + 1) * lg); }
         const float cdecay = expf(64.0f * lg);
         const int vrow = (tid & 255) >> 2, vch = tid & 3;
         const float zeta = expf((float)(63 - vrow) * lg);
+        const int prow = tid >> 3, pch = tid & 7;
         f32x4 accS[2][2];
 #pragma unroll
         for (int a = 0; a < 2; ++a)
 #pragma unroll
             for (int c = 0; c < 2; ++c) accS[a][c] = (f32x4){0.f, 0.f, 0.f, 0.f};
-        for (int i = tid; i < 16896 / 4; i += NTHREADS) ((LAS unsigned*)St)[i] = 0u;
+        for (int i = tid; i < 16896 / 4; i += NTHREADS) ((LAS unsigned*)St0)[i] = 0u;
         const bf16_t* qb = proj + (size_t)(b * SEQ) * RIN + h * 256;
         const bf16_t* kb = qb + 2048;
         bf16_t* vb = proj + (size_t)(b * SEQ) * RIN + 4096 + h * 512 + vs * 32;
-        u32x4 rq[4], rk[4], rv;
-#pragma unroll
-        for (int i = 0; i < 4; ++i) { const int idx = i * 512 + tid, row = idx >> 5, ch = idx & 31; rq[i] = *(const u32x4*)(qb + (size_t)row * RIN + ch * 8); rk[i] = *(const u32x4*)(kb + (size_t)row * RIN + ch * 8); }
-        rv = (u32x4){0u, 0u, 0u, 0u};
-        if (tid < 256) rv = *(const u32x4*)(vb + (size_t)vrow * RIN + vch * 8);
-        for (int c = 0; c < 128; ++c) {
-#pragma unroll
-            for (int i = 0; i < 4; ++i) { const int idx = i * 512 + tid, row = idx >> 5, ch = idx & 31; *(LAS u32x4*)(Qs + row * QS + ch * 16) = rq[i]; *(LAS u32x4*)(Ks + row * QS + ch * 16) = rk[i]; }
+        const bf16_t* pb = Pg + ((size_t)(b * SEQ + prow) * 8 + h) * 64 + pch * 8;
+        u32x4 rq[2][4], rk[2][4], rv[2], rp[2];
+#define RET_LOAD(S_, cc_) do { const size_t ro_ = (size_t)(cc_) * 64 * RIN; \
+            _Pragma("unroll") for (int i = 0; i < 4; ++i) { const int idx = i * 512 + tid, row = idx >> 5, ch = idx & 31; rq[S_][i] = *(const u32x4*)(qb + ro_ + (size_t)row * RIN + ch * 8); rk[S_][i] = *(const u32x4*)(kb + ro_ + (size_t)row * RIN + ch * 8); } \
+            if (tid < 256) rv[S_] = *(const u32x4*)(vb + ro_ + (size_t)vrow * RIN + vch * 8); \
+            rp[S_] = *(const u32x4*)(pb + (size_t)(cc_) * 64 * 512); } while (0)
+        rv[0] = (u32x4){0u, 0u, 0u, 0u}; rv[1] = rv[0];
+        RET_LOAD(0, 0); RET_LOAD(1, 1);
+        for (int c0 = 0; c0 < 128; c0 += 2) {
+#pragma unroll
+          for (int par = 0; par < 2; ++par) {
+            const int c = c0 + par;
+            LAS unsigned char* Stc = St0 + par * 16896; LAS unsigned char* Stn = St0 + (par ^ 1) * 16896;
+#pragma unroll
+            for (int i = 0; i < 4; ++i) { const int idx = i * 512 + tid, row = idx >> 5, ch = idx & 31; *(LAS u32x4*)(Qs + row * QS + ch * 16) = rq[par][i]; *(LAS u32x4*)(Ks + row * QS + ch * 16) = rk[par][i]; }
             if (tid < 256) {
-                *(LAS u32x4*)(Vs + vrow * VS + vch * 16) = rv;
-                u32x4 z; z.x = pk2(bflo(rv.x) * zeta, bfhi(rv.x) * zeta); z.y = pk2(bflo(rv.y) * zeta, bfhi(rv.y) * zeta);
-                z.z = pk2(bflo(rv.z) * zeta, bfhi(rv.z) * zeta); z.w = pk2(bflo(rv.w) * zeta, bfhi(rv.w) * zeta);
+                const u32x4 rvv = rv[par];
+                *(LAS u32x4*)(Vs + vrow * VS + vch * 16) = rvv;
+                u32x4 z; z.x = pk2(bflo(rvv.x) * zeta, bfhi(rvv.x) * zeta); z.y = pk2(bflo(rvv.y) * zeta, bfhi(rvv.y) * zeta);
+                z.z = pk2(bflo(rvv.z) * zeta, bfhi(rvv.z) * zeta); z.w = pk2(bflo(rvv.w) * zeta, bfhi(rvv.w) * zeta);
                 *(LAS u32x4*)(Vz + vrow * VS + vch * 16) = z;
             }
-            __syncthreads();
-            if (c + 1 < 128) {
-                const size_t ro = (size_t)(c + 1) * 64 * RIN;
-#pragma unroll
-                for (int i = 0; i < 4; ++i) { const int idx = i * 512 + tid, row = idx >> 5, ch = idx & 31; rq[i] = *(const u32x4*)(qb + ro + (size_t)row * RIN + ch * 8); rk[i] = *(const u32x4*)(kb + ro + (size_t)row * RIN + ch * 8); }
-                if (tid < 256) rv = *(const u32x4*)(vb + ro + (size_t)vrow * RIN + vch * 8);
-            }
-            f32x4 aP0 = {0.f, 0.f, 0.f, 0.f}, aP1 = {0.f, 0.f, 0.f, 0.f}, aX = {0.f, 0.f, 0.f, 0.f};
-#pragma unroll
-            for (int ks = 0; ks < 8; ++ks) {
-                const bf16x8 a = *(const LAS bf16x8*)(Qs + (lm * 16 + fr) * QS + ks * 64 + fq * 16);
-                const bf16x8 b0 = *(const LAS bf16x8*)(Ks + ((c2 * 2 + 0) * 16 + fr) * QS + ks * 64 + fq * 16);
-                const bf16x8 b1 = *(const LAS bf16x8*)(Ks + ((c2 * 2 + 1) * 16 + fr) * QS + ks * 64 + fq * 16);
-                const bf16x8 bs = *(const LAS bf16x8*)(St + (c2 * 16 + fr) * QS + ks * 64 + fq * 16);
-                aP0 = __builtin_amdgcn_mfma_f32_16x16x32_bf16(a, b0, aP0, 0, 0, 0);
-                aP1 = __builtin_amdgcn_mfma_f32_16x16x32_bf16(a, b1, aP1, 0, 0, 0);
-                aX = __builtin_amdgcn_mfma_f32_16x16x32_bf16(a, bs, aX, 0, 0, 0);
-            }
-#pragma unroll
-            for (int j = 0; j < 4; ++j) { const int l = lm * 16 + fq * 4 + j;
-                *(LAS bf16_t*)(Ps + l * PS + ((c2 * 2 + 0) * 16 + fr) * 2) = (bf16_t)f2bf(aP0[j] * dm[0][j]);
-                *(LAS bf16_t*)(Ps + l * PS + ((c2 * 2 + 1) * 16 + fr) * 2) = (bf16_t)f2bf(aP1[j] * dm[1][j]); }
-            __syncthreads();
-            f32x4 aI = {0.f, 0.f, 0.f, 0.f};
+            *(LAS u32x4*)(Ps + prow * PS + pch * 16) = rp[par];
+            LDS_BARRIER();
+            if (c + 2 < 128) RET_LOAD(par, c + 2);
+            f32x4 aX0 = {0.f, 0.f, 0.f, 0.f}, aX1 = {0.f, 0.f, 0.f, 0.f}, aI = {0.f, 0.f, 0.f, 0.f};
+#pragma unroll
+            for (int ks = 0; ks < 8; ks += 2) {
+                const bf16x8 a0 = *(const LAS bf16x8*)(Qs + (lm * 16 + fr) * QS + ks * 64 + fq * 16);
+                const bf16x8 s0 = *(const LAS bf16x8*)(Stc + (c2 * 16 + fr) * QS + ks * 64 + fq * 16);
+                const bf16x8 a1 = *(const LAS bf16x8*)(Qs + (lm * 16 + fr) * QS + (ks + 1) * 64 + fq * 16);
+                const bf16x8 s1 = *(const LAS bf16x8*)(Stc + (c2 * 16 + fr) * QS + (ks + 1) * 64 + fq * 16);
+                aX0 = __builtin_amdgcn_mfma_f32_16x16x32_bf16(a0, s0, aX0, 0, 0, 0);
+                aX1 = __builtin_amdgcn_mfma_f32_16x16x32_bf16(a1, s1, aX1, 0, 0, 0);
+            }
 #pragma unroll
             for (int ks = 0; ks < 2; ++ks) {
                 const bf16x8 a = *(const LAS bf16x8*)(Ps + (lm * 16 + fr) * PS + ks * 64 + fq * 16);
@@ -382,7 +428,7 @@
             {
                 bf16_t* ob = vb + (size_t)(c * 64) * RIN + c2 * 16 + fr;
 #pragma unroll
-                for (int j = 0; j < 4; ++j) { const int l = lm * 16 + fq * 4 + j; ob[(size_t)l * RIN] = (bf16_t)f2bf(aI[j] + aX[j] * xi[j]); }
+                for (int j = 0; j < 4; ++j) { const int l = lm * 16 + fq * 4 + j; ob[(size_t)l * RIN] = (bf16_t)f2bf(aI[j] + (aX0[j] + aX1[j]) * xi[j]); }
             }
 #pragma unroll
             for (int a = 0; a < 2; ++a)
@@ -404,10 +450,12 @@
 #pragma unroll
                 for (int cc = 0; cc < 2; ++cc) {
                     u32x2 w; w.x = pk2(accS[a][cc][0], accS[a][cc][1]); w.y = pk2(accS[a][cc][2], accS[a][cc][3]);
-                    *(LAS u32x2*)(St + (cc * 16 + fr) * QS + ((wid * 2 + a) * 16 + fq * 4) * 2) = w;
+                    *(LAS u32x2*)(Stn + (cc * 16 + fr) * QS + ((wid * 2 + a) * 16 + fq * 4) * 2) = w;
                 }
-            __syncthreads();
-        }
+            LDS_BARRIER();
+          }
+        }
+#undef RET_LOAD
     }
 }
 
@@ -437,17 +485,23 @@
     }
 }
 
-__device__ __forceinline__ void ssd_pre(const bf16_t* proj, bf16_t* halo, float* dtv, const float* dt_bias, int wg, int G) {
-    const int gt = wg * NTHREADS + otid(), gs = G * NTHREADS;
+__device__ __forceinline__ void ssd_pre(const bf16_t* proj, bf16_t* halo, float* dtv, float* acv, const float* dt_bias, const float* a_log, int wg, int G) {
+    const int tid = otid();
+    const int gt = wg * NTHREADS + tid, gs = G * NTHREADS;
     for (int e = gt; e < 256 * 3 * 768; e += gs) {
         const int oc = e % 768, r = (e / 768) % 3, ck = e / (768 * 3);
         const u32x4 v = *(const u32x4*)(proj + (size_t)(ck * 64 + 61 + r) * SINP + 4096 + oc * 8);
         *(u32x4*)(halo + ((size_t)ck * 3 + r) * 6144 + oc * 8) = v;
     }
-    for (int e = gt; e < T * 64; e += gs) {
-        const int t = e >> 6, hd = e & 63;
-        const float x = bf2f(proj[(size_t)t * SINP + 10240 + hd]) + dt_bias[hd];
-        dtv[e] = x > 20.f ? x : log1pf(expf(x));
+    const int wave = tid >> 6, lane = tid & 63;
+    for (int task = wg * 8 + wave; task < 256 * 64; task += G * 8) {
+        const int ck = task >> 6, hd = task & 63;
+        const float x = bf2f(proj[(size_t)(ck * 64 + lane) * SINP + 10240 + hd]) + dt_bias[hd];
+        const float dt = x > 20.f ? x : log1pf(expf(x));
+        float sa = dt * (-expf(a_log[hd]));
+#pragma unroll
+        for (int o = 1; o < 64; o <<= 1) { const float tt = __shfl_up(sa, o); if (lane >= o) sa += tt; }
+        dtv[(size_t)task * 64 + lane] = dt; acv[(size_t)task * 64 + lane] = sa;
     }
 }
 __device__ __forceinline__ void ssd_conv(bf16_t* proj, const bf16_t* halo, const float* cw, const float* cb, int wg, int G) {
@@ -486,80 +540,118 @@
     }
 }
 
-__device__ __forceinline__ void ssd_scan(bf16_t* proj, const float* dtv, const float* a_log, const float* d_skip, LAS unsigned char* lds, int wg, int G) {
+__device__ __forceinline__ void ssd_cb(const bf16_t* proj, bf16_t* CBg, LAS unsigned char* lds, int wg, int G) {
+    const int tid = otid(), lane = tid & 63, wid = __builtin_amdgcn_readfirstlane(tid >> 6), fr = lane & 15, fq = lane >> 4;
+    constexpr int CS = 272;
+    LAS unsigned char* Cs = lds; LAS unsigned char* Bs = lds + 17408;
+    const int lm = wid >> 1, c2 = wid & 1;
+    u32x4 rc[2], rb[2];
+    int u = wg;
+    if (u < 2048) {
+        const bf16_t* bb = proj + (size_t)((u >> 3) * 64) * SINP + 8192 + (u & 7) * 128;
+#pragma unroll
+        for (int i = 0; i < 2; ++i) { const int idx = i * 512 + tid, row = idx >> 4, ch = idx & 15; rb[i] = *(const u32x4*)(bb + (size_t)row * SINP + ch * 8); rc[i] = *(const u32x4*)(bb + 1024 + (size_t)row * SINP + ch * 8); }
+    }
+    for (; u < 2048; u += G) {
+        const int g = u & 7, t0 = (u >> 3) * 64;
+#pragma unroll
+        for (int i = 0; i < 2; ++i) { const int idx = i * 512 + tid, row = idx >> 4, ch = idx & 15; *(LAS u32x4*)(Cs + row * CS + ch * 16) = rc[i]; *(LAS u32x4*)(Bs + row * CS + ch * 16) = rb[i]; }
+        LDS_BARRIER();
+        const int un = u + G;
+        if (un < 2048) {
+            const bf16_t* bb = proj + (size_t)((un >> 3) * 64) * SINP + 8192 + (un & 7) * 128;
+#pragma unroll
+            for (int i = 0; i < 2; ++i) { const int idx = i * 512 + tid, row = idx >> 4, ch = idx & 15; rb[i] = *(const u32x4*)(bb + (size_t)row * SINP + ch * 8); rc[i] = *(const u32x4*)(bb + 1024 + (size_t)row * SINP + ch * 8); }
+        }
+        f32x4 aW0 = {0.f, 0.f, 0.f, 0.f}, aW1 = {0.f, 0.f, 0.f, 0.f};
+#pragma unroll
+        for (int ks = 0; ks < 4; ++ks) {
+            const bf16x8 a = *(const LAS bf16x8*)(Cs + (lm * 16 + fr) * CS + ks * 64 + fq * 16);
+            const bf16x8 b0 = *(const LAS bf16x8*)(Bs + ((c2 * 2 + 0) * 16 + fr) * CS + ks * 64 + fq * 16);
+            const bf16x8 b1 = *(const LAS bf16x8*)(Bs + ((c2 * 2 + 1) * 16 + fr) * CS + ks * 64 + fq * 16);
+            aW0 = __builtin_amdgcn_mfma_f32_16x16x32_bf16(a, b0, aW0, 0, 0, 0);
+            aW1 = __builtin_amdgcn_mfma_f32_16x16x32_bf16(a, b1, aW1, 0, 0, 0);
+        }
+#pragma unroll
+        for (int j = 0; j < 4; ++j) { const int l = lm * 16 + fq * 4 + j;
+            bf16_t* pp = CBg + ((size_t)(t0 + l) * 8 + g) * 64 + (c2 * 2) * 16 + fr;
+            pp[0] = (bf16_t)f2bf(aW0[j]); pp[16] = (bf16_t)f2bf(aW1[j]); }
+        LDS_BARRIER();
+    }
+}
+
+__device__ __forceinline__ void ssd_scan(bf16_t* proj, const bf16_t* CBg, const float* dtv, const float* acv, const float* d_skip, LAS unsigned char* lds, int wg, int G) {
     const int tid = otid(), lane = tid & 63, wid = __builtin_amdgcn_readfirstlane(tid >> 6), fr = lane & 15, fq = lane >> 4;
     constexpr int CS = 272, XS = 80, WS = 144;
     LAS unsigned char* Cs = lds; LAS unsigned char* Bs = lds + 17408; LAS unsigned char* Xs = lds + 34816; LAS unsigned char* Xw = lds + 39936; LAS unsigned char* Zs = lds + 45056;
-    LAS unsigned char* Ws = lds + 50176; LAS unsigned char* Sts = lds + 59392; LAS float* acum = (LAS float*)(lds + 68096); LAS float* dts = (LAS float*)(lds + 68352);
+    LAS unsigned char* Ws = lds + 50176; LAS unsigned char* Sts0 = lds + 59392; LAS float* acum = (LAS float*)(lds + 76800);
     const int lm = wid >> 1, c2 = wid & 1;
     for (int unit = wg; unit < 256; unit += G) {
         const int grp = unit & 7, ii = unit >> 3, b = ii >> 4, hd = grp * 8 + ((ii & 15) >> 1), ph = ii & 1;
-        const float an = -expf(a_log[hd]), dsk = d_skip[hd];
+        const float dsk = d_skip[hd];
         f32x4 accT[2];
         accT[0] = (f32x4){0.f, 0.f, 0.f, 0.f}; accT[1] = (f32x4){0.f, 0.f, 0.f, 0.f};
-        for (int i = tid; i < 8704 / 4; i += NTHREADS) ((LAS unsigned*)Sts)[i] = 0u;
+        for (int i = tid; i < 8704 / 4; i += NTHREADS) ((LAS unsigned*)Sts0)[i] = 0u;
         const bf16_t* base = proj + (size_t)(b * SEQ) * SINP;
         const bf16_t* bb = base + 8192 + grp * 128;
         const bf16_t* cbp = base + 9216 + grp * 128;
         bf16_t* xb = (bf16_t*)base + 4096 + hd * 64 + ph * 32;
         const bf16_t* zb = base + hd * 64 + ph * 32;
-        const float* dtp = dtv + (size_t)(b * SEQ) * 64 + hd;
         const int xrow = (tid & 255) >> 2, xch = tid & 3;
-        u32x4 rc[2], rb[2], rxz; float rdt = 0.f;
-#pragma unroll
-        for (int i = 0; i < 2; ++i) { const int idx = i * 512 + tid, row = idx >> 4, ch = idx & 15; rc[i] = *(const u32x4*)(cbp + (size_t)row * SINP + ch * 8); rb[i] = *(const u32x4*)(bb + (size_t)row * SINP + ch * 8); }
-        rxz = *(const u32x4*)((tid < 256 ? (const bf16_t*)xb : zb) + (size_t)xrow * SINP + xch * 8);
-        if (wid == 0) rdt = dtp[(size_t)lane * 64];
-        for (int c = 0; c < 128; ++c) {
-#pragma unroll
-            for (int i = 0; i < 2; ++i) { const int idx = i * 512 + tid, row = idx >> 4, ch = idx & 15; *(LAS u32x4*)(Cs + row * CS + ch * 16) = rc[i]; *(LAS u32x4*)(Bs + row * CS + ch * 16) = rb[i]; }
-            *(LAS u32x4*)((tid < 256 ? Xs : Zs) + xrow * XS + xch * 16) = rxz;
-            if (wid == 0) {
-                float s = rdt * an;
-#pragma unroll
-                for (int o = 1; o < 64; o <<= 1) { const float tt = __shfl_up(s, o); if (lane >= o) s += tt; }
-                acum[lane] = s; dts[lane] = rdt;
-            }
-            __syncthreads();
-            if (c + 1 < 128) {
-                const size_t ro = (size_t)(c + 1) * 64 * SINP;
-#pragma unroll
-                for (int i = 0; i < 2; ++i) { const int idx = i * 512 + tid, row = idx >> 4, ch = idx & 15; rc[i] = *(const u32x4*)(cbp + ro + (size_t)row * SINP + ch * 8); rb[i] = *(const u32x4*)(bb + ro + (size_t)row * SINP + ch * 8); }
-                rxz = *(const u32x4*)((tid < 256 ? (const bf16_t*)xb : zb) + ro + (size_t)xrow * SINP + xch * 8);
-                if (wid == 0) rdt = dtp[((size_t)(c + 1) * 64 + lane) * 64];
-            }
+        const int wrow = tid >> 3, ws0 = (tid & 7) * 8;
+        const bf16_t* cgp = CBg + ((size_t)(b * SEQ + wrow) * 8 + grp) * 64 + ws0;
+        const float* dtp = dtv + ((size_t)(b * 128) * 64 + hd) * 64;
+        const float* acp = acv + ((size_t)(b * 128) * 64 + hd) * 64;
+        u32x4 rc[2][2], rb[2][2], rxz[2], rcb[2]; f32x4 rds[2][2], ras[2][2]; float ral[2], rax[2], rdx[2], rat[2], ra0[2] = {0.f, 0.f};
+#define SSD_PREFETCH(S_, cc_) do { const size_t ro_ = (size_t)(cc_) * 64 * SINP; \
+            _Pragma("unroll") for (int i = 0; i < 2; ++i) { const int idx = i * 512 + tid, row = idx >> 4, ch = idx & 15; rc[S_][i] = *(const u32x4*)(cbp + ro_ + (size_t)row * SINP + ch * 8); rb[S_][i] = *(const u32x4*)(bb + ro_ + (size_t)row * SINP + ch * 8); } \
+            rxz[S_] = *(const u32x4*)((tid < 256 ? (const bf16_t*)xb : zb) + ro_ + (size_t)xrow * SINP + xch * 8); \
+            rcb[S_] = *(const u32x4*)(cgp + (size_t)(cc_) * 64 * 512); \
+            const float* d_ = dtp + (size_t)(cc_) * 4096; const float* a_ = acp + (size_t)(cc_) * 4096; \
+            rds[S_][0] = *(const f32x4*)(d_ + ws0); rds[S_][1] = *(const f32x4*)(d_ + ws0 + 4); ras[S_][0] = *(const f32x4*)(a_ + ws0); ras[S_][1] = *(const f32x4*)(a_ + ws0 + 4); \
+            ral[S_] = a_[wrow]; rax[S_] = a_[xrow]; rdx[S_] = d_[xrow]; rat[S_] = a_[63]; if (tid < 64) ra0[S_] = a_[tid]; } while (0)
+        SSD_PREFETCH(0, 0); SSD_PREFETCH(1, 1);
+        for (int c0 = 0; c0 < 128; c0 += 2) {
+#pragma unroll
+          for (int par = 0; par < 2; ++par) {
+            const int c = c0 + par;
+            LAS unsigned char* Stc = Sts0 + par * 8704; LAS unsigned char* Stn = Sts0 + (par ^ 1) * 8704;
+#pragma unroll
+            for (int i = 0; i < 2; ++i) { const int idx = i * 512 + tid, row = idx >> 4, ch = idx & 15; *(LAS u32x4*)(Cs + row * CS + ch * 16) = rc[par][i]; *(LAS u32x4*)(Bs + row * CS + ch * 16) = rb[par][i]; }
+            const u32x4 rxv = rxz[par];
+            *(LAS u32x4*)((tid < 256 ? Xs : Zs) + xrow * XS + xch * 16) = rxv;
+            if (tid < 256) {
+                const float f = rdx[par] * expf(rat[par] - rax[par]);
+                u32x4 z; z.x = pk2(bflo(rxv.x) * f, bfhi(rxv.x) * f); z.y = pk2(bflo(rxv.y) * f, bfhi(rxv.y) * f); z.z = pk2(bflo(rxv.z) * f, bfhi(rxv.z) * f); z.w = pk2(bflo(rxv.w) * f, bfhi(rxv.w) * f);
+                *(LAS u32x4*)(Xw + xrow * XS + xch * 16) = z;
+            }
+            {
+                const u32x4 rcv = rcb[par];
+                const float cv[8] = {bflo(rcv.x), bfhi(rcv.x), bflo(rcv.y), bfhi(rcv.y), bflo(rcv.z), bfhi(rcv.z), bflo(rcv.w), bfhi(rcv.w)};
+                float wv[8];
+#pragma unroll
+                for (int e = 0; e < 8; ++e) { const float as = e < 4 ? ras[par][0][e & 3] : ras[par][1][e & 3], ds = e < 4 ? rds[par][0][e & 3] : rds[par][1][e & 3];
+                    wv[e] = (wrow >= ws0 + e) ? cv[e] * expf(ral[par] - as) * ds : 0.f; }
+                u32x4 w; w.x = pk2(wv[0], wv[1]); w.y = pk2(wv[2], wv[3]); w.z = pk2(wv[4], wv[5]); w.w = pk2(wv[6], wv[7]);
+                *(LAS u32x4*)(Ws + wrow * WS + ws0 * 2) = w;
+            }
+            if (tid < 64) acum[tid] = ra0[par];
+            LDS_BARRIER();
+            if (c + 2 < 128) SSD_PREFETCH(par, c + 2);
             const float atot = acum[63];
-            float al[4], as_[2], ds_[2];
+            float al[4];
 #pragma unroll
             for (int j = 0; j < 4; ++j) al[j] = acum[lm * 16 + fq * 4 + j];
-#pragma unroll
-            for (int t = 0; t < 2; ++t) { as_[t] = acum[(c2 * 2 + t) * 16 + fr]; ds_[t] = dts[(c2 * 2 + t) * 16 + fr]; }
-            if (tid < 256) {
-                const float f = dts[xrow] * expf(atot - acum[xrow]);
-                const u32x4 xv = *(const LAS u32x4*)(Xs + xrow * XS + xch * 16);
-                u32x4 z; z.x = pk2(bflo(xv.x) * f, bfhi(xv.x) * f); z.y = pk2(bflo(xv.y) * f, bfhi(xv.y) * f); z.z = pk2(bflo(xv.z) * f, bfhi(xv.z) * f); z.w = pk2(bflo(xv.w) * f, bfhi(xv.w) * f);
-                *(LAS u32x4*)(Xw + xrow * XS + xch * 16) = z;
-            }
-            f32x4 aW0 = {0.f, 0.f, 0.f, 0.f}, aW1 = {0.f, 0.f, 0.f, 0.f}, aY = {0.f, 0.f, 0.f, 0.f};
-#pragma unroll
-            for (int ks = 0; ks < 4; ++ks) {
-                const bf16x8 a = *(const LAS bf16x8*)(Cs + (lm * 16 + fr) * CS + ks * 64 + fq * 16);
-                const bf16x8 b0 = *(const LAS bf16x8*)(Bs + ((c2 * 2 + 0) * 16 + fr) * CS + ks * 64 + fq * 16);
-                const bf16x8 b1 = *(const LAS bf16x8*)(Bs + ((c2 * 2 + 1) * 16 + fr) * CS + ks * 64 + fq * 16);
-                const bf16x8 bs = *(const LAS bf16x8*)(Sts + (c2 * 16 + fr) * CS + ks * 64 + fq * 16);
-                aW0 = __builtin_amdgcn_mfma_f32_16x16x32_bf16(a, b0, aW0, 0, 0, 0);
-                aW1 = __builtin_amdgcn_mfma_f32_16x16x32_bf16(a, b1, aW1, 0, 0, 0);
-                aY = __builtin_amdgcn_mfma_f32_16x16x32_bf16(a, bs, aY, 0, 0, 0);
-            }
-#pragma unroll
-            for (int j = 0; j < 4; ++j) { const int l = lm * 16 + fq * 4 + j;
-                const int s0 = (c2 * 2 + 0) * 16 + fr, s1 = (c2 * 2 + 1) * 16 + fr;
-                const float w0 = (l >= s0) ? aW0[j] * expf(al[j] - as_[0]) * ds_[0] : 0.f;
-                const float w1 = (l >= s1) ? aW1[j] * expf(al[j] - as_[1]) * ds_[1] : 0.f;
-                *(LAS bf16_t*)(Ws + l * WS + s0 * 2) = (bf16_t)f2bf(w0);
-                *(LAS bf16_t*)(Ws + l * WS + s1 * 2) = (bf16_t)f2bf(w1); }
-            __syncthreads();
-            f32x4 aD = {0.f, 0.f, 0.f, 0.f};
+            f32x4 aY0 = {0.f, 0.f, 0.f, 0.f}, aY1 = {0.f, 0.f, 0.f, 0.f}, aD = {0.f, 0.f, 0.f, 0.f};
+#pragma unroll
+            for (int ks = 0; ks < 4; ks += 2) {
+                const bf16x8 a0 = *(const LAS bf16x8*)(Cs + (lm * 16 + fr) * CS + ks * 64 + fq * 16);
+                const bf16x8 s0 = *(const LAS bf16x8*)(Stc + (c2 * 16 + fr) * CS + ks * 64 + fq * 16);
+                const bf16x8 a1 = *(const LAS bf16x8*)(Cs + (lm * 16 + fr) * CS + (ks + 1) * 64 + fq * 16);
+                const bf16x8 s1 = *(const LAS bf16x8*)(Stc + (c2 * 16 + fr) * CS + (ks + 1) * 64 + fq * 16);
+                aY0 = __builtin_amdgcn_mfma_f32_16x16x32_bf16(a0, s0, aY0, 0, 0, 0);
+                aY1 = __builtin_amdgcn_mfma_f32_16x16x32_bf16(a1, s1, aY1, 0, 0, 0);
+            }
 #pragma unroll
             for (int ks = 0; ks < 2; ++ks) {
                 const bf16x8 a = *(const LAS bf16x8*)(Ws + (lm * 16 + fr) * WS + ks * 64 + fq * 16);
@@ -572,7 +664,7 @@
 #pragma unroll
                 for (int j = 0; j < 4; ++j) { const int l = lm * 16 + fq * 4 + j;
                     const float xv = bf2f(*(const LAS bf16_t*)(Xs + l * XS + pc * 2)), zv = bf2f(*(const LAS bf16_t*)(Zs + l * XS + pc * 2));
-                    const float y = aD[j] + aY[j] * expf(al[j]) + dsk * xv;
+                    const float y = aD[j] + (aY0[j] + aY1[j]) * expf(al[j]) + dsk * xv;
                     ob[(size_t)l * SINP] = (bf16_t)f2bf(y * silu(zv)); }
             }
             const float sdec = expf(atot);
@@ -588,10 +680,12 @@
 #pragma unroll
             for (int pi = 0; pi < 2; ++pi) {
                 u32x2 w; w.x = pk2(accT[pi][0], accT[pi][1]); w.y = pk2(accT[pi][2], accT[pi][3]);
-                *(LAS u32x2*)(Sts + (pi * 16 + fr) * CS + (wid * 16 + fq * 4) * 2) = w;
-            }
-            __syncthreads();
-        }
+                *(LAS u32x2*)(Stn + (pi * 16 + fr) * CS + (wid * 16 + fq * 4) * 2) = w;
+            }
+            LDS_BARRIER();
+          }
+        }
+#undef SSD_PREFETCH
     }
 }
 
@@ -692,14 +786,14 @@
     bf16_t* WA = (bf16_t*)(p.ws + OFF_WA); bf16_t* WB = (bf16_t*)(p.ws + OFF_WB);
     bf16_t* ACT = (bf16_t*)(p.ws + OFF_ACT); bf16_t* U_ACT = (bf16_t*)(p.ws + OFF_ACT + HID_BYTES); bf16_t* F_ACT = (bf16_t*)(p.ws + OFF_ACT + HID_BYTES);
     bf16_t* U_R2 = (bf16_t*)(p.ws + OFF_R2); bf16_t* MF_R2 = (bf16_t*)(p.ws + OFF_R2);
-    float* ROT = (float*)(p.ws + OFF_ROT); bf16_t* HALO = (bf16_t*)(p.ws + OFF_HALO); float* DTV = (float*)(p.ws + OFF_DTV);
+    float* ROT = (float*)(p.ws + OFF_ROT); bf16_t* HALO = (bf16_t*)(p.ws + OFF_HALO); float* DTV = (float*)(p.ws + OFF_DTV); float* ACV = (float*)(p.ws + OFF_ACV); bf16_t* CBG = (bf16_t*)(p.ws + OFF_CBG); bf16_t* PG = (bf16_t*)p.out; bf16_t* HB1 = (bf16_t*)p.out; bf16_t* HB2 = (bf16_t*)(p.ws + OFF_ACT + HID_BYTES + 67108864);
 
 #define GEMM(KIND, ...) do { const pg8::Gemm gd = pg8::Gemm{__VA_ARGS__}; pg8::StaticOrder S; S.init(gd.M, gd.N, G, wg); pg8::gemm_phase<KIND>(lds, gd, S); GSYNC(); } while (0)
     unsigned* barw = (unsigned*)(p.ws + OFF_BAR);
     volatile LAS unsigned* bst = (volatile LAS unsigned*)(lds + LDS_STAGE);
     if (wg == 0) for (int i = threadIdx.x; i < XCD_BAR_WORDS; i += NTHREADS) barw[i] = 0u;
     if (threadIdx.x < 2) bst[threadIdx.x] = 0u;
-    norm_pass(NormDesc{0, p.x, nullptr, nullptr, nullptr, p.nmp, U_R2}, wg, G);
+    norm_pass(NormDesc{0, p.x, nullptr, nullptr, nullptr, p.nmp, U_R2, 0, 0}, wg, G);
     convert_w(ConvDesc{p.ret_w_in, WA, 2048, RIN, RIN, 1}, lds, wg, G);
     convert_w(ConvDesc{p.ret_w_out, WB, 4096, 2048, 2048, 0}, lds, wg, G);
     rot_table(ROT, wg, G);
@@ -707,32 +801,34 @@
     const XcdBarrier xb = xcd_barrier_post(barw, bst);
 #define GSYNC() xcd_barrier(xb)
     GEMM(3, U_R2, WA, T, RIN, 2048, 2048, 3, ACT, RIN, ROT);
-    ret_scan(ACT, lds, wg, G); GSYNC();
+    ret_pre(ACT, PG, lds, wg, G); GSYNC();
+    ret_scan(ACT, PG, lds, wg, G); GSYNC();
     ret_gn(ACT, p.ret_gn_w, wg, G); GSYNC();
     GEMM(1, ACT + 8192, WB, T, 2048, 4096, RIN, 1, MF_R2, 2048, nullptr);
-    norm_pass(NormDesc{1, MF_R2, p.x, p.out, p.nmq, p.nfp, U_ACT}, wg, G);
+    norm_pass(NormDesc{1, MF_R2, p.x, HB1, p.nmq, p.nfp, U_ACT, 0, 1}, wg, G);
     convert_w(ConvDesc{p.w_up, WA, 2048, DFF, DFF, 0}, lds, wg, G);
     convert_w(ConvDesc{p.w_down, WB, DFF, 2048, 2048, 0}, lds, wg, G);
     GSYNC();
     GEMM(2, U_ACT, WA, T, DFF, 2048, 2048, 2, ACT, DFF, nullptr);
     GEMM(1, ACT, WB, T, 2048, DFF, DFF, 1, F_ACT, 2048, nullptr);
-    norm_pass(NormDesc{1, F_ACT, p.out, p.out, p.nfq, p.nmp + DM, U_R2}, wg, G);
+    norm_pass(NormDesc{1, F_ACT, HB1, HB1, p.nfq, p.nmp + DM, U_R2, 1, 1}, wg, G);
     convert_w(ConvDesc{p.ssd_w_in, WA, 2048, SIN, SINP, 0}, lds, wg, G);
     convert_w(ConvDesc{p.ssd_w_out, WB, 4096, 2048, 2048, 0}, lds, wg, G);
     GSYNC();
     GEMM(1, U_R2, WA, T, SINP, 2048, 2048, 1, ACT, SINP, nullptr);
-    ssd_pre(ACT, HALO, DTV, p.dt_bias, wg, G); GSYNC();
+    ssd_pre(ACT, HALO, DTV, ACV, p.dt_bias, p.a_log, wg, G); GSYNC();
     ssd_conv(ACT, HALO, p.conv_w, p.conv_b, wg, G); GSYNC();
-    ssd_scan(ACT, DTV, p.a_log, p.d_skip, lds, wg, G); GSYNC();
+    ssd_cb(ACT, CBG, lds, wg, G); GSYNC();
+    ssd_scan(ACT, CBG, DTV, ACV, p.d_skip, lds, wg, G); GSYNC();
     ssd_norm(ACT, p.ssd_norm_w, wg, G); GSYNC();
     GEMM(1, ACT + 4096, WB, T, 2048, 4096, SINP, 1, MF_R2, 2048, nullptr);
-    norm_pass(NormDesc{1, MF_R2, p.out, p.out, p.nmq + DM, p.nfp + DM, U_ACT}, wg, G);
+    norm_pass(NormDesc{1, MF_R2, HB1, HB2, p.nmq + DM, p.nfp + DM, U_ACT, 1, 1}, wg, G);
     convert_w(ConvDesc{p.w_up + (size_t)2048 * DFF, WA, 2048, DFF, DFF, 0}, lds, wg, G);
     convert_w(ConvDesc{p.w_down + (size_t)DFF * 2048, WB, DFF, 2048, 2048, 0}, lds, wg, G);
     GSYNC();
     GEMM(2, U_ACT, WA, T, DFF, 2048, 2048, 2, ACT, DFF, nullptr);
     GEMM(1, ACT, WB, T, 2048, DFF, DFF, 1, F_ACT, 2048, nullptr);
-    norm_pass(NormDesc{2, F_ACT, p.out, p.out, p.nfq + DM, nullptr, nullptr}, wg, G);
+    norm_pass(NormDesc{2, F_ACT, HB2, p.out, p.nfq + DM, nullptr, nullptr, 1, 0}, wg, G);
 #undef GEMM
 #undef GSYNC
 }
```

New measurement: 5.120 ms. Within noise of the previous version (-0.6%).
